# Optimization experiments

Measured on AMD Instinct MI355X. Metric: run time of the kernel, lower is better.

Reference implementation:

```python
"""One inference step (1 layer) of a hybrid decoder whose layer runs two token mixers as
parallel head groups (Hymba-style) followed by a SwiGLU FFN, with sandwich RMSNorm.

Mixer head groups, all reading the same pre-normed input through ONE combined input projection:
  A) multi-scale retention (RetNet): 4 heads, per-head decay gamma_h = 1 - 2^(-5-h), rotary q/k,
     chunkwise-recurrent form (chunk 128), per-head RMS group norm, swish output gate.
  B) multi-scale causal pooling (PoolFormer): 4 channel groups, trailing-window means over 2/4/8/16
     positions (cumulative-sum form) minus the token, per-group linear map, per-channel scale.
The two group outputs are concatenated and mapped by ONE output projection.

Inputs:
  x_prompt   (BATCH, SEQ, D_MODEL)           positions 0..SEQ-1, fresh sequences
  x_sample   (DEC_BATCH, DEC_SEQ, D_MODEL)   positions PAST_LEN..PAST_LEN+DEC_SEQ-1
  state_ret  (DEC_BATCH, RET_HEADS, RET_DK, RET_DV)  retention recurrent state after PAST_LEN tokens
  state_pool (DEC_BATCH, POOL_BUF, POOL_WIDTH)       last POOL_BUF (=15) pooling-mixer input rows
  weights (see setup_inputs)
Outputs (tuple):
  y_prompt          (BATCH, SEQ, D_MODEL)
  y_sample          (DEC_BATCH, DEC_SEQ, D_MODEL)
  new_ret_prompt    (BATCH, RET_HEADS, RET_DK, RET_DV)
  new_pool_prompt   (BATCH, POOL_BUF, POOL_WIDTH)
  new_ret_sample    (DEC_BATCH, RET_HEADS, RET_DK, RET_DV)
  new_pool_sample   (DEC_BATCH, POOL_BUF, POOL_WIDTH)
"""
import math
import jax, jax.numpy as jnp
from jax import lax

D_MODEL = 2048
BATCH = 4
SEQ = 2048
DEPTH = 1
DEC_BATCH = 128
DEC_SEQ = 8
PAST_LEN = 16384

MIX_WIDTH = D_MODEL
RET_HEADS = 4
RET_DK = 256
RET_DV = 256
RET_WIDTH = RET_HEADS * RET_DV
RET_CHUNK = 128
ROPE_BASE = 10000.0
POOL_WINDOWS = (2, 4, 8, 16)
POOL_GROUPS = len(POOL_WINDOWS)
POOL_WIDTH = MIX_WIDTH - RET_WIDTH
POOL_GC = POOL_WIDTH // POOL_GROUPS
POOL_BUF = max(POOL_WINDOWS) - 1
D_FF = int(math.ceil(8 * D_MODEL / 3 / 256) * 256)
IN_WIDTH = 2 * RET_HEADS * RET_DK + 2 * RET_WIDTH + POOL_WIDTH
EPS = 1e-6


def rms_norm(x, w):
    xf = x.astype(jnp.float32)
    y = xf * lax.rsqrt(jnp.mean(xf * xf, axis=-1, keepdims=True) + EPS)
    return (y * w.astype(jnp.float32)).astype(x.dtype)


def rope(x, pos):
    d = x.shape[-1]
    inv_freq = 1.0 / (ROPE_BASE ** (jnp.arange(0, d, 2, dtype=jnp.float32) / d))
    ang = pos[:, None] * inv_freq[None, :]
    cos = jnp.cos(ang)[None, :, None, :]
    sin = jnp.sin(ang)[None, :, None, :]
    x1, x2 = x[..., : d // 2], x[..., d // 2:]
    return jnp.concatenate([x1 * cos - x2 * sin, x2 * cos + x1 * sin], axis=-1)


def retention_chunk(S, qkv, log_gamma):
    q, k, v = qkv
    C = q.shape[2]
    idx = jnp.arange(C, dtype=jnp.float32)
    diff = idx[:, None] - idx[None, :]
    lg = log_gamma[:, None, None]
    decay = jnp.where(diff[None] >= 0, jnp.exp(jnp.maximum(diff[None], 0.0) * lg), 0.0)
    scores = jnp.einsum('bhid,bhjd->bhij', q, k) * decay[None]
    o_inner = jnp.einsum('bhij,bhje->bhie', scores, v)
    q_dec = jnp.exp((idx[None, :] + 1.0) * log_gamma[:, None])
    o_cross = jnp.einsum('bhid,bhde->bhie', q, S) * q_dec[None, :, :, None]
    k_dec = jnp.exp((C - 1.0 - idx[None, :]) * log_gamma[:, None])
    S_new = jnp.exp(C * log_gamma)[None, :, None, None] * S + jnp.einsum(
        'bhjd,bhje->bhde', k * k_dec[None, :, :, None], v)
    return S_new, o_inner + o_cross


def retention(q, k, v, S0):
    B, H, L, dk = q.shape
    dv = v.shape[-1]
    log_gamma = jnp.log(1.0 - 2.0 ** (-5.0 - jnp.arange(H, dtype=jnp.float32)))
    C = RET_CHUNK if L % RET_CHUNK == 0 else L
    n = L // C

    def to_chunks(t):
        return t.reshape(B, H, n, C, t.shape[-1]).transpose(2, 0, 1, 3, 4)

    S_fin, o = lax.scan(lambda S, c: retention_chunk(S, c, log_gamma), S0,
                        (to_chunks(q), to_chunks(k), to_chunks(v)))
    o = o.transpose(1, 2, 0, 3, 4).reshape(B, H, L, dv)
    return o, S_fin


def multiscale_pool(u, buf, start):
    B, L, _ = u.shape
    xp = jnp.concatenate([buf.astype(jnp.float32), u.astype(jnp.float32)], axis=1)
    cs = jnp.concatenate([jnp.zeros((B, 1, POOL_WIDTH), jnp.float32),
                          jnp.cumsum(xp, axis=1)], axis=1)
    pos = start + jnp.arange(L, dtype=jnp.float32)
    outs = []
    for g, w in enumerate(POOL_WINDOWS):
        sl = slice(g * POOL_GC, (g + 1) * POOL_GC)
        hi = cs[:, POOL_BUF + 1:POOL_BUF + 1 + L, sl]
        lo = cs[:, POOL_BUF + 1 - w:POOL_BUF + 1 - w + L, sl]
        cnt = jnp.minimum(pos + 1.0, float(w))[None, :, None]
        outs.append((hi - lo) / cnt)
    mean = jnp.concatenate(outs, axis=-1)
    pooled = mean - u.astype(jnp.float32)
    new_buf = xp[:, -POOL_BUF:, :]
    return pooled, new_buf


def hybrid_layer(x, S0, pool_buf, start, norm_mix_pre, norm_mix_post, w_in, ret_norm_w,
                 w_pool, pool_scale, w_out, norm_ffn_pre, norm_ffn_post, w_gate, w_up, w_down):
    B, L, _ = x.shape
    pos = start + jnp.arange(L, dtype=jnp.float32)
    h = rms_norm(x, norm_mix_pre)
    proj = h @ w_in
    o1 = RET_HEADS * RET_DK
    o2 = 2 * o1
    o3 = o2 + RET_WIDTH
    o4 = o3 + RET_WIDTH
    q = proj[..., :o1].astype(jnp.float32).reshape(B, L, RET_HEADS, RET_DK)
    k = proj[..., o1:o2].astype(jnp.float32).reshape(B, L, RET_HEADS, RET_DK)
    v = proj[..., o2:o3].astype(jnp.float32).reshape(B, L, RET_HEADS, RET_DV)
    g = proj[..., o3:o4]
    u = proj[..., o4:]
    q = rope(q, pos)
    k = rope(k, pos) * (RET_DK ** -0.5)
    o, S_new = retention(q.transpose(0, 2, 1, 3), k.transpose(0, 2, 1, 3),
                         v.transpose(0, 2, 1, 3), S0.astype(jnp.float32))
    o = o.transpose(0, 2, 1, 3)
    o = o * lax.rsqrt(jnp.mean(o * o, axis=-1, keepdims=True) + EPS)
    o = o * ret_norm_w.astype(jnp.float32).reshape(RET_HEADS, RET_DV)
    ret_out = (jax.nn.silu(g.astype(jnp.float32)) * o.reshape(B, L, RET_WIDTH)).astype(x.dtype)

    pooled, new_buf = multiscale_pool(u, pool_buf, start)
    pooled = pooled.astype(x.dtype).reshape(B, L, POOL_GROUPS, POOL_GC)
    pool_out = jnp.einsum('blgc,gcd->blgd', pooled, w_pool).reshape(B, L, POOL_WIDTH) * pool_scale

    mix = jnp.concatenate([ret_out, pool_out.astype(x.dtype)], axis=-1) @ w_out
    x = x + rms_norm(mix, norm_mix_post)
    hf = rms_norm(x, norm_ffn_pre)
    ff = (jax.nn.silu(hf @ w_gate) * (hf @ w_up)) @ w_down
    x = x + rms_norm(ff, norm_ffn_post)
    return x, S_new, new_buf


def setup_inputs(seed: int = 0) -> dict:
    key = jax.random.key(seed)
    ks = jax.random.split(key, 20)
    f32 = jnp.float32

    def nrm(k, shape, scale):
        return jax.random.normal(k, shape, f32) * scale

    return {
        "x_prompt": nrm(ks[0], (BATCH, SEQ, D_MODEL), 1.0),
        "x_sample": nrm(ks[1], (DEC_BATCH, DEC_SEQ, D_MODEL), 1.0),
        "state_ret": nrm(ks[2], (DEC_BATCH, RET_HEADS, RET_DK, RET_DV), 0.1),
        "state_pool": nrm(ks[3], (DEC_BATCH, POOL_BUF, POOL_WIDTH), 1.0),
        "norm_mix_pre": 1.0 + nrm(ks[4], (D_MODEL,), 0.02),
        "norm_mix_post": 1.0 + nrm(ks[5], (D_MODEL,), 0.02),
        "w_in": nrm(ks[6], (D_MODEL, IN_WIDTH), D_MODEL ** -0.5),
        "ret_norm_w": 1.0 + nrm(ks[7], (RET_WIDTH,), 0.02),
        "w_pool": nrm(ks[8], (POOL_GROUPS, POOL_GC, POOL_GC), POOL_GC ** -0.5),
        "pool_scale": 1.0 + nrm(ks[9], (POOL_WIDTH,), 0.02),
        "w_out": nrm(ks[10], (MIX_WIDTH, D_MODEL), MIX_WIDTH ** -0.5),
        "norm_ffn_pre": 1.0 + nrm(ks[11], (D_MODEL,), 0.02),
        "norm_ffn_post": 1.0 + nrm(ks[12], (D_MODEL,), 0.02),
        "w_gate": nrm(ks[13], (D_MODEL, D_FF), D_MODEL ** -0.5),
        "w_up": nrm(ks[14], (D_MODEL, D_FF), D_MODEL ** -0.5),
        "w_down": nrm(ks[15], (D_FF, D_MODEL), D_FF ** -0.5),
    }


def reference(x_prompt, x_sample, state_ret, state_pool, norm_mix_pre, norm_mix_post, w_in,
              ret_norm_w, w_pool, pool_scale, w_out, norm_ffn_pre, norm_ffn_post,
              w_gate, w_up, w_down):
    weights = (norm_mix_pre, norm_mix_post, w_in, ret_norm_w, w_pool, pool_scale, w_out,
               norm_ffn_pre, norm_ffn_post, w_gate, w_up, w_down)
    yp = x_prompt
    Sp = jnp.zeros((BATCH, RET_HEADS, RET_DK, RET_DV), jnp.float32)
    bp = jnp.zeros((BATCH, POOL_BUF, POOL_WIDTH), x_prompt.dtype)
    for _ in range(DEPTH):
        yp, Sp, bp = hybrid_layer(yp, Sp, bp, 0.0, *weights)
    ys = x_sample
    Ss, bs = state_ret, state_pool
    for _ in range(DEPTH):
        ys, Ss, bs = hybrid_layer(ys, Ss, bs, float(PAST_LEN), *weights)
    new_ret_prompt = Sp.astype(x_prompt.dtype)
    new_pool_prompt = bp.astype(x_prompt.dtype)
    new_ret_sample = Ss.astype(state_ret.dtype)
    new_pool_sample = bs.astype(state_pool.dtype)
    return (yp, ys, new_ret_prompt, new_pool_prompt, new_ret_sample, new_pool_sample)
```

## Files before the change

kernel.hip:

```cpp
#include <hip/hip_runtime.h>
#include <hip/hip_cooperative_groups.h>
#include <cstdio>
#include <cstdint>
namespace cg = cooperative_groups;

#ifndef MK_N_LAUNCHES
#define MK_N_LAUNCHES 1
#endif

#define GAS __attribute__((address_space(1)))
#define LAS __attribute__((address_space(3)))
typedef unsigned short bf16_t;
typedef short bf16x8 __attribute__((ext_vector_type(8)));
typedef float f32x2 __attribute__((ext_vector_type(2)));
typedef float f32x4 __attribute__((ext_vector_type(4)));
typedef float f32x16 __attribute__((ext_vector_type(16)));
typedef unsigned u32x2 __attribute__((ext_vector_type(2)));
typedef unsigned u32x4 __attribute__((ext_vector_type(4)));

constexpr int D = 2048, MP = 8192, MS = 1024, M = MP + MS, SEQ = 2048;
constexpr int INW = 5120, DFF = 5632, NGU = 2 * DFF;
constexpr int PLD = 256;
constexpr size_t PTILE = (size_t)9216 * 256;
constexpr int NPOS = 2048 + 8;
constexpr float EPS = 1e-6f;
constexpr int NWAVES = 8, NTHR = 512;

constexpr size_t O_Y = 0, O_RETP = (size_t)M * D, O_POOLP = O_RETP + 4 * 4 * 65536, O_RETS = O_POOLP + 4 * 15 * 1024, O_POOLS = O_RETS + (size_t)128 * 4 * 65536, O_END = O_POOLS + 128 * 15 * 1024;

constexpr size_t MiB = 1u << 20;
constexpr size_t WS_CTL = 0, CTL_ZERO_BYTES = 1 * MiB;
constexpr size_t CTL_MS_OFF = 16384, CTL_MS_BYTES = 16384;
constexpr size_t WS_CS = 1 * MiB;
constexpr size_t WS_WPOOL = 4 * MiB;
constexpr size_t WS_WIN = 8 * MiB;
constexpr size_t WS_WOUT = 28 * MiB;
constexpr size_t WS_WGU = 36 * MiB;
constexpr size_t WS_WD = 80 * MiB;
constexpr size_t WS_H = 102 * MiB;
constexpr size_t WS_PROJ = 138 * MiB;
constexpr size_t WS_MIX = 228 * MiB;
constexpr size_t WS_UT = 264 * MiB;
constexpr size_t WS_SCT = 296 * MiB;
constexpr size_t WS_POOLED = 328 * MiB;
constexpr size_t WS_MO = 346 * MiB;
constexpr size_t WS_HID = 138 * MiB;
constexpr size_t WS_FF = 382 * MiB;
constexpr size_t WS_PART3 = 264 * MiB;
constexpr size_t WS_PART5 = 296 * MiB;
#ifndef SPLIT_MODE
#define SPLIT_MODE 1
#endif
constexpr size_t WS_END = 418 * MiB;
static_assert(WS_HID + (size_t)M * DFF * 2 <= WS_UT, "hid overlay");

constexpr int CW_BAR = 4096;
constexpr int LDS_BYTES = 147456;
constexpr int RING_BYTES = 131072, MISC_OFF = RING_BYTES + 320, ARG_OFF = RING_BYTES + 512;

__device__ __forceinline__ unsigned f2bf(float f) { unsigned u = __builtin_bit_cast(unsigned, f); return (u + 0x7fffu + ((u >> 16) & 1u)) >> 16; }
__device__ __forceinline__ unsigned cvt_pk_bf16(float lo, float hi) { unsigned r; asm volatile("v_cvt_pk_bf16_f32 %0, %1, %2" : "=v"(r) : "v"(lo), "v"(hi)); return r; }
__device__ __forceinline__ unsigned pk2(float lo, float hi) { unsigned r; asm("v_cvt_pk_bf16_f32 %0, %1, %2" : "=v"(r) : "v"(lo), "v"(hi)); return r; }
__device__ __forceinline__ float bflo(unsigned w) { return __builtin_bit_cast(float, w << 16); }
__device__ __forceinline__ float bfhi(unsigned w) { return __builtin_bit_cast(float, w & 0xffff0000u); }
__device__ __forceinline__ float bf2f(bf16_t b) { return __builtin_bit_cast(float, (unsigned)b << 16); }
__device__ __forceinline__ float wave_sum(float v) {
#pragma unroll
    for (int o = 1; o < 64; o <<= 1) v += __shfl_xor(v, o);
    return v;
}
__device__ __forceinline__ float silu(float x) { return x * __builtin_amdgcn_rcpf(1.0f + __builtin_amdgcn_exp2f(-1.4426950408889634f * x)); }
__device__ __forceinline__ float lg2gamma(int h) { return h == 0 ? -0.04580368961312479f : h == 1 ? -0.02272007650008353f : h == 2 ? -0.011315313227834146f : -0.005646563141142063f; }
#define LDS_WAIT() asm volatile("s_waitcnt lgkmcnt(0)" ::: "memory")
__device__ __forceinline__ int opaque(int x) { asm volatile("" : "+v"(x)); return x; }

namespace pg8 {
constexpr int BM = 256, BK = 64, HALF = 128, HTB = HALF * BK * 2, STAGE_BYTES = 8 * HTB, NXCD = 8, WGM = 8;
__host__ __device__ __forceinline__ int lds_byte(int r, int c) { const int st = (r >> 4) * 2 + (c >> 5), rr = r & 15, cc = c & 31, ob = rr * 64 + cc * 2; return st * 1024 + (ob ^ (((ob >> 9) & 1) << 5)); }
__host__ __device__ __forceinline__ void stage_rc(int b, int& R, int& C) { const int st = b / 1024, sb = b % 1024, swz = sb ^ (((sb >> 9) & 1) << 5); R = (st >> 1) * 16 + swz / 64; C = (st & 1) * 32 + (swz % 64) / 2; }
__host__ __device__ __forceinline__ int perm32(int rho) { const int n = rho >> 4, i = rho & 15; return 8 * (i >> 2) + 4 * n + (i & 3); }

struct Unit { int pm, pn, kt0, nkt, role; };
struct Gemm { const bf16_t* A; const bf16_t* Bt; int lda, ldb, K, a_pn_col; };
struct HybridOrder {
    int nM, nN, nwg, G, c, Rs, P, n32, q, mode;
    __device__ void init(int nM_, int nN_, int K, int G_, int c_, int Rs_, int mode_ = 0) {
        mode = mode_; nM = nM_; nN = nN_; nwg = nM * nN; G = G_; c = c_; Rs = Rs_; P = K / (2 * BK); n32 = G / NXCD; q = nwg / NXCD;
    }
    __device__ void tile(int wgid, Unit& u) const {
        const int nig = WGM * nN, gid = wgid / nig, fm = gid * WGM, gsz = (nM - fm) < WGM ? (nM - fm) : WGM;
        u.pm = fm + ((wgid % nig) % gsz); u.pn = (wgid % nig) / gsz;
    }
    __device__ bool next(int i, Unit& u) const {
        const int x = c % NXCD, j = c / NXCD;
        if (mode == 1) {
            if (i == 0) { u.pm = 8 * (x >> 1) + (j & 7); u.pn = 4 * (x & 1) + (j >> 3); u.kt0 = 0; u.nkt = 2 * P; u.role = 0; return true; }
            if (i == 1) { u.pm = 32 + (j >> 3); u.pn = j & 7; const int lo = x * P / 8, hi = (x + 1) * P / 8; u.kt0 = 2 * lo; u.nkt = 2 * (hi - lo); u.role = 3; return true; }
            return false;
        }
        if (i >= Rs || i * n32 + j >= q) return false;
        tile(x * q + i * n32 + j, u); u.kt0 = 0; u.nkt = 2 * P; u.role = 0; return true;
    }
};
struct SkBuf { bf16_t* part; };

template <class Epi>
__device__ __forceinline__ void gemm_phase(LAS unsigned char* lds, const Gemm g, const HybridOrder& S, const Epi& E, const SkBuf sk) {
    const int tid = threadIdx.x, wid = __builtin_amdgcn_readfirstlane(tid >> 6), lane = tid & 63, wr = wid >> 2, wc = wid & 3, fr = lane & 15, fq = lane >> 4;
    unsigned voffA[2], voffB[2];
#pragma unroll
    for (int i = 0; i < 2; ++i) { int R, C; stage_rc(tid * 16 + i * 8192, R, C); const int Rb = (R & ~31) + perm32(R & 31);
        voffA[i] = (unsigned)(R * g.lda + C) * 2u; voffB[i] = (unsigned)(Rb * g.ldb + C) * 2u; }
    const size_t kstep = (size_t)(BK * 2);
    const size_t hstepA = (size_t)HALF * g.lda * 2, hstepB = (size_t)HALF * g.ldb * 2;
    const unsigned ldsw = (unsigned)wid * 1024u;
    const int aoff = lds_byte(wr * 64 + fr, fq * 8), boff = lds_byte(wc * 32 + fr, fq * 8);
#define PG8_UA(u) ((const char*)g.A + ((size_t)(u).pm * BM * g.lda + (size_t)(u).pn * g.a_pn_col + (size_t)(u).kt0 * BK) * 2)
#define PG8_UB(u) ((const char*)g.Bt + ((size_t)(u).pn * BM * g.ldb + (size_t)(u).kt0 * BK) * 2)
#define PG8_SA(b, h) (((b) * 2 + (h)) * HTB)
#define PG8_SB(b, h) ((4 + (b) * 2 + (h)) * HTB)
#define PG8_STAGE(bufoff, gbase, voff) do { _Pragma("unroll") for (int _i = 0; _i < 2; ++_i) \
        __builtin_amdgcn_global_load_lds((const unsigned*)((const char*)(gbase) + (voff)[_i]), (LAS unsigned*)(lds + (bufoff) + ldsw + _i * 8192), 16, 0, 0); } while (0)
#define PG8_LDA(dst, b, h) do { _Pragma("unroll") for (int m = 0; m < 4; ++m) _Pragma("unroll") for (int k = 0; k < 2; ++k) dst[m][k] = *(const LAS bf16x8*)(lds + PG8_SA(b, h) + aoff + m * 2048 + k * 1024); } while (0)
#define PG8_LDB(dst, b, h) do { _Pragma("unroll") for (int n = 0; n < 2; ++n) _Pragma("unroll") for (int k = 0; k < 2; ++k) dst[n][k] = *(const LAS bf16x8*)(lds + PG8_SB(b, h) + boff + n * 2048 + k * 1024); } while (0)
#define PG8_MMA(ai, bj, At, Bt) do { __builtin_amdgcn_s_setprio(1); _Pragma("unroll") for (int m = 0; m < 4; ++m) _Pragma("unroll") for (int n = 0; n < 2; ++n) _Pragma("unroll") for (int k = 0; k < 2; ++k) \
        acc[ai][bj][m][n] = __builtin_amdgcn_mfma_f32_16x16x32_bf16(Bt[n][k], At[m][k], acc[ai][bj][m][n], 0, 0, 0); __builtin_amdgcn_s_setprio(0); } while (0)
#define PG8_WAIT_V(n) asm volatile("s_waitcnt vmcnt(" #n ")" ::: "memory")
#define PG8_WAIT_L(n) asm volatile("s_waitcnt lgkmcnt(" #n ")" ::: "memory")
#define PG8_BAR __builtin_amdgcn_s_barrier()
#define PG8_SCHED __builtin_amdgcn_sched_barrier(0)
    Unit cur, nxt; int ui = 0;
    if (!S.next(0, cur)) return;
    f32x4 acc[2][2][4][2];
#pragma unroll
    for (int a = 0; a < 2; ++a)
#pragma unroll
        for (int b = 0; b < 2; ++b)
#pragma unroll
            for (int m = 0; m < 4; ++m)
#pragma unroll
                for (int n = 0; n < 2; ++n) acc[a][b][m][n] = (f32x4){0.f, 0.f, 0.f, 0.f};
    bf16x8 At[4][2], B0[2][2], B1[2][2];
    const char* cA = PG8_UA(cur); const char* cB = PG8_UB(cur);
    PG8_STAGE(PG8_SB(0, 0), cB, voffB); PG8_STAGE(PG8_SB(0, 1), cB + hstepB, voffB); PG8_STAGE(PG8_SA(0, 0), cA, voffA); PG8_STAGE(PG8_SA(0, 1), cA + hstepA, voffA);
    if (wr == 1) PG8_BAR;
    PG8_WAIT_V(2); PG8_BAR;
    PG8_STAGE(PG8_SB(1, 0), cB + kstep, voffB); PG8_STAGE(PG8_SA(1, 0), cA + kstep, voffA); PG8_STAGE(PG8_SB(1, 1), cB + hstepB + kstep, voffB);
    PG8_WAIT_V(6); PG8_BAR;
    for (;;) {
        const bool has_next = S.next(ui + 1, nxt);
        const char* nA = has_next ? PG8_UA(nxt) : cA; const char* nB = has_next ? PG8_UB(nxt) : cB;
        const int nt = cur.nkt;
        for (int t = 0; t < nt; t += 2) {
            const bool last = (t == nt - 2);
            const char* a1 = cA + (size_t)(t + 1) * kstep;
            const char* a2 = last ? nA : cA + (size_t)(t + 2) * kstep; const char* b2 = last ? nB : cB + (size_t)(t + 2) * kstep;
            const char* a3 = a2 + kstep; const char* b3 = b2 + kstep;
            PG8_LDB(B0, 0, 0); PG8_LDB(B1, 0, 1); PG8_SCHED; PG8_LDA(At, 0, 0); PG8_STAGE(PG8_SA(1, 1), a1 + hstepA, voffA);
            PG8_WAIT_V(8); PG8_WAIT_L(0); PG8_BAR; PG8_MMA(0, 0, At, B0); PG8_MMA(0, 1, At, B1); PG8_BAR; PG8_SCHED;
            PG8_LDA(At, 0, 1); PG8_STAGE(PG8_SB(0, 0), b2, voffB); PG8_STAGE(PG8_SB(0, 1), b2 + hstepB, voffB); PG8_STAGE(PG8_SA(0, 0), a2, voffA);
            PG8_WAIT_V(8); PG8_WAIT_L(0); PG8_BAR; PG8_MMA(1, 0, At, B0); PG8_MMA(1, 1, At, B1); PG8_BAR; PG8_SCHED;
            PG8_LDB(B0, 1, 0); PG8_LDB(B1, 1, 1); PG8_SCHED; PG8_LDA(At, 1, 0); PG8_STAGE(PG8_SA(0, 1), a2 + hstepA, voffA);
            PG8_WAIT_V(8); PG8_WAIT_L(0); PG8_BAR; PG8_MMA(0, 0, At, B0); PG8_MMA(0, 1, At, B1); PG8_BAR; PG8_SCHED;
            PG8_LDA(At, 1, 1); PG8_STAGE(PG8_SB(1, 0), b3, voffB); PG8_STAGE(PG8_SB(1, 1), b3 + hstepB, voffB); PG8_STAGE(PG8_SA(1, 0), a3, voffA);
            PG8_WAIT_V(8); PG8_WAIT_L(0); PG8_BAR; PG8_MMA(1, 0, At, B0); PG8_MMA(1, 1, At, B1); PG8_BAR; PG8_SCHED;
        }
        if (wr == 0) PG8_BAR;
        if (cur.role == 3) {
            bf16_t* O = sk.part + (size_t)(S.c % NXCD) * 1024 * 2048;
            const int row0 = (cur.pm - 32) * BM + wr * 64 + fr, col0 = cur.pn * BM + wc * 32 + 8 * fq;
#pragma unroll
            for (int ai = 0; ai < 2; ++ai)
#pragma unroll
                for (int m = 0; m < 4; ++m) {
                    bf16_t* rp = O + (size_t)(row0 + ai * HALF + m * 16) * 2048 + col0;
#pragma unroll
                    for (int bj = 0; bj < 2; ++bj) {
                        u32x4 wv; wv.x = cvt_pk_bf16(acc[ai][bj][m][0][0], acc[ai][bj][m][0][1]); wv.y = cvt_pk_bf16(acc[ai][bj][m][0][2], acc[ai][bj][m][0][3]);
                        wv.z = cvt_pk_bf16(acc[ai][bj][m][1][0], acc[ai][bj][m][1][1]); wv.w = cvt_pk_bf16(acc[ai][bj][m][1][2], acc[ai][bj][m][1][3]);
                        *(GAS u32x4*)(rp + bj * HALF) = wv;
                    }
                }
        } else {
            E(acc, cur, wr, wc, fr, fq);
        }
        if (!has_next) break;
#pragma unroll
        for (int a = 0; a < 2; ++a)
#pragma unroll
            for (int b = 0; b < 2; ++b)
#pragma unroll
                for (int m = 0; m < 4; ++m)
#pragma unroll
                    for (int n = 0; n < 2; ++n) acc[a][b][m][n] = (f32x4){0.f, 0.f, 0.f, 0.f};
        cur = nxt; cA = nA; cB = nB; ++ui;
        if (wr == 1) PG8_BAR;
    }
    PG8_WAIT_V(0);
    PG8_BAR;
#undef PG8_UA
#undef PG8_UB
#undef PG8_SA
#undef PG8_SB
#undef PG8_STAGE
#undef PG8_LDA
#undef PG8_LDB
#undef PG8_MMA
#undef PG8_WAIT_V
#undef PG8_WAIT_L
#undef PG8_BAR
#undef PG8_SCHED
}

__device__ __forceinline__ void st8(bf16_t* p, const f32x4 v0, const f32x4 v1) {
    u32x4 w; w.x = cvt_pk_bf16(v0[0], v0[1]); w.y = cvt_pk_bf16(v0[2], v0[3]); w.z = cvt_pk_bf16(v1[0], v1[1]); w.w = cvt_pk_bf16(v1[2], v1[3]);
    *(GAS u32x4*)p = w;
}
struct EpiProj {
    bf16_t* P; const float* cs;
    __device__ __forceinline__ void operator()(const f32x4 (&acc)[2][2][4][2], const Unit& u, int wr, int wc, int fr, int fq) const {
        const int row0 = u.pm * BM + wr * 64 + fr, type = u.pn >> 2, cl = wc * 32 + 8 * fq;
        bf16_t* Pt = P + (size_t)u.pn * PTILE + cl;
        if (type <= 1) {
            const float sc = type == 1 ? 0.0625f : 1.0f;
            const GAS f32x4* tb = (const GAS f32x4*)cs + (size_t)(cl >> 3) * 4 * NPOS;
#pragma unroll
            for (int ai = 0; ai < 2; ++ai) {
                u32x4 res[4][2];
                f32x4 tt[4][4];
#pragma unroll
                for (int m = 0; m < 4; ++m) { const int row = row0 + ai * HALF + m * 16; const int pidx = row < MP ? (row & (SEQ - 1)) : SEQ + ((row - MP) & 7);
#pragma unroll
                    for (int q = 0; q < 4; ++q) tt[m][q] = tb[(size_t)q * NPOS + pidx]; }
#pragma unroll
                for (int m = 0; m < 4; ++m) {
                    const f32x4 t0 = tt[m][0], t1 = tt[m][1], t2 = tt[m][2], t3 = tt[m][3];
                    const f32x4 x1a = acc[ai][0][m][0], x1b = acc[ai][0][m][1], x2a = acc[ai][1][m][0], x2b = acc[ai][1][m][1];
                    f32x4 o1a, o1b, o2a, o2b;
                    o1a[0] = (x1a[0] * t0[0] - x2a[0] * t0[1]) * sc; o2a[0] = (x2a[0] * t0[0] + x1a[0] * t0[1]) * sc;
                    o1a[1] = (x1a[1] * t0[2] - x2a[1] * t0[3]) * sc; o2a[1] = (x2a[1] * t0[2] + x1a[1] * t0[3]) * sc;
                    o1a[2] = (x1a[2] * t1[0] - x2a[2] * t1[1]) * sc; o2a[2] = (x2a[2] * t1[0] + x1a[2] * t1[1]) * sc;
                    o1a[3] = (x1a[3] * t1[2] - x2a[3] * t1[3]) * sc; o2a[3] = (x2a[3] * t1[2] + x1a[3] * t1[3]) * sc;
                    o1b[0] = (x1b[0] * t2[0] - x2b[0] * t2[1]) * sc; o2b[0] = (x2b[0] * t2[0] + x1b[0] * t2[1]) * sc;
                    o1b[1] = (x1b[1] * t2[2] - x2b[1] * t2[3]) * sc; o2b[1] = (x2b[1] * t2[2] + x1b[1] * t2[3]) * sc;
                    o1b[2] = (x1b[2] * t3[0] - x2b[2] * t3[1]) * sc; o2b[2] = (x2b[2] * t3[0] + x1b[2] * t3[1]) * sc;
                    o1b[3] = (x1b[3] * t3[2] - x2b[3] * t3[3]) * sc; o2b[3] = (x2b[3] * t3[2] + x1b[3] * t3[3]) * sc;
                    u32x4 w1, w2;
                    w1.x = cvt_pk_bf16(o1a[0], o1a[1]); w1.y = cvt_pk_bf16(o1a[2], o1a[3]); w1.z = cvt_pk_bf16(o1b[0], o1b[1]); w1.w = cvt_pk_bf16(o1b[2], o1b[3]);
                    w2.x = cvt_pk_bf16(o2a[0], o2a[1]); w2.y = cvt_pk_bf16(o2a[2], o2a[3]); w2.z = cvt_pk_bf16(o2b[0], o2b[1]); w2.w = cvt_pk_bf16(o2b[2], o2b[3]);
                    res[m][0] = w1; res[m][1] = w2;
                }
                asm volatile("" ::: "memory");
#pragma unroll
                for (int m = 0; m < 4; ++m) {
                    bf16_t* rp = Pt + (size_t)(row0 + ai * HALF + m * 16) * PLD;
                    *(GAS u32x4*)rp = res[m][0]; *(GAS u32x4*)(rp + HALF) = res[m][1];
                }
                asm volatile("" ::: "memory");
            }
        } else {
            const bool act = type == 3;
#pragma unroll
            for (int ai = 0; ai < 2; ++ai)
#pragma unroll
                for (int m = 0; m < 4; ++m) {
                    bf16_t* rp = Pt + (size_t)(row0 + ai * HALF + m * 16) * PLD;
#pragma unroll
                    for (int bj = 0; bj < 2; ++bj) {
                        f32x4 v0 = acc[ai][bj][m][0], v1 = acc[ai][bj][m][1];
                        if (act) {
#pragma unroll
                            for (int i = 0; i < 4; ++i) { v0[i] = silu(v0[i]); v1[i] = silu(v1[i]); }
                        }
                        st8(rp + bj * HALF, v0, v1);
                    }
                }
        }
    }
};
struct EpiPlain {
    bf16_t* O; int ldc, coff; const float* scale;
    __device__ __forceinline__ void operator()(const f32x4 (&acc)[2][2][4][2], const Unit& u, int wr, int wc, int fr, int fq) const {
        const int row0 = u.pm * BM + wr * 64 + fr, cl = wc * 32 + 8 * fq, col0 = u.pn * BM + cl;
        f32x4 s[2][2];
#pragma unroll
        for (int bj = 0; bj < 2; ++bj)
#pragma unroll
            for (int n = 0; n < 2; ++n) s[bj][n] = scale ? *(const GAS f32x4*)(scale + col0 + bj * HALF + 4 * n) : (f32x4){1.f, 1.f, 1.f, 1.f};
#pragma unroll
        for (int ai = 0; ai < 2; ++ai)
#pragma unroll
            for (int m = 0; m < 4; ++m) {
                bf16_t* rp = O + (size_t)(row0 + ai * HALF + m * 16) * ldc + coff + col0;
#pragma unroll
                for (int bj = 0; bj < 2; ++bj) st8(rp + bj * HALF, acc[ai][bj][m][0] * s[bj][0], acc[ai][bj][m][1] * s[bj][1]);
            }
    }
};
struct EpiGU {
    bf16_t* Hd;
    __device__ __forceinline__ void operator()(const f32x4 (&acc)[2][2][4][2], const Unit& u, int wr, int wc, int fr, int fq) const {
        const int row0 = u.pm * BM + wr * 64 + fr, cl = wc * 32 + 8 * fq, col0 = u.pn * HALF + cl;
#pragma unroll
        for (int ai = 0; ai < 2; ++ai)
#pragma unroll
            for (int m = 0; m < 4; ++m) {
                f32x4 v0, v1;
#pragma unroll
                for (int i = 0; i < 4; ++i) { v0[i] = silu(acc[ai][0][m][0][i]) * acc[ai][1][m][0][i]; v1[i] = silu(acc[ai][0][m][1][i]) * acc[ai][1][m][1][i]; }
                st8(Hd + (size_t)(row0 + ai * HALF + m * 16) * DFF + col0, v0, v1);
            }
    }
};
}

#define XB_TMO      128
#define XB_XCNT(j)  (256  + 64 * (j))
#define XB_XSUB(j)  (1280 + 64 * (j))
#define XB_XGEN(j)  (2304 + 64 * (j))
#define XB_TOP      3328
#define XB_TOPGEN   3392
#define XCD_BAR_WORDS 3456
#define XB_SPIN_CAP (1u << 18)
__device__ __forceinline__ unsigned xb_ld(unsigned* p)              { return __hip_atomic_load(p, __ATOMIC_RELAXED, __HIP_MEMORY_SCOPE_AGENT); }
__device__ __forceinline__ unsigned xb_add(unsigned* p, unsigned v) { return __hip_atomic_fetch_add(p, v, __ATOMIC_RELAXED, __HIP_MEMORY_SCOPE_AGENT); }
__device__ __forceinline__ unsigned xb_xcc_id() { return (unsigned)__builtin_amdgcn_s_getreg((3 << 11) | 20) & 0xFu; }
#define XB_SPIN(cond, bar) do { unsigned _sp = 0; while (cond) { __builtin_amdgcn_s_sleep(1); \
    if ((++_sp & 255u) == 0u) { if (xb_ld(&(bar)[XB_TMO])) break; if (_sp > XB_SPIN_CAP) { atomicAdd(&(bar)[XB_TMO], 1u); break; } } } } while (0)
__device__ __forceinline__ void xcd_barrier_post(unsigned* bar) {
    if (threadIdx.x == 0) (void)xb_add(&bar[XB_XCNT(xb_xcc_id())], 1u);
}
__device__ __forceinline__ void xcd_barrier_complete(unsigned* bar, unsigned x, unsigned& nloc, unsigned& nx) {
    const unsigned G = gridDim.x * gridDim.y * gridDim.z;
    unsigned sum, cnt, mine, sp = 0u;
    for (;;) {
        sum = 0u; cnt = 0u; mine = 0u;
#pragma unroll
        for (unsigned j = 0; j < 16; ++j) { const unsigned c = xb_ld(&bar[XB_XCNT(j)]); sum += c; cnt += (c > 0u) ? 1u : 0u; mine = (j == x) ? c : mine; }
        if (sum == G) break;
        __builtin_amdgcn_s_sleep(1);
        if ((++sp & 255u) == 0u) { if (xb_ld(&bar[XB_TMO])) break; if (sp > XB_SPIN_CAP) { atomicAdd(&bar[XB_TMO], 1u); break; } }
    }
    nloc = mine > 0u ? mine : 1u; nx = cnt > 0u ? cnt : 1u;
}
__device__ __forceinline__ void xcd_barrier(unsigned* bar, volatile LAS unsigned* st) {
    asm volatile("s_waitcnt vmcnt(0)" ::: "memory");
    __syncthreads();
    if (threadIdx.x == 0) {
        const unsigned x = xb_xcc_id();
        __builtin_amdgcn_s_waitcnt(0);
        unsigned nloc = st[0], nx = st[1];
        if (nloc == 0u) { xcd_barrier_complete(bar, x, nloc, nx); st[0] = nloc; st[1] = nx; }
        const unsigned old = xb_add(&bar[XB_XSUB(x)], 1u);
        const unsigned gen = old / nloc;
        if (old + 1u == (gen + 1u) * nloc) {
            __builtin_amdgcn_fence(__ATOMIC_RELEASE, "agent");
            asm volatile("s_waitcnt vmcnt(0)" ::: "memory");
            const unsigned og = xb_add(&bar[XB_TOP], 1u);
            const unsigned tg = og / nx;
            if (og + 1u == (tg + 1u) * nx) xb_add(&bar[XB_TOPGEN], 1u);
            else XB_SPIN(xb_ld(&bar[XB_TOPGEN]) == tg, bar);
            __builtin_amdgcn_fence(__ATOMIC_ACQUIRE, "agent");
            xb_add(&bar[XB_XGEN(x)], 1u);
            asm volatile("s_waitcnt vmcnt(0)" ::: "memory");
        } else {
            XB_SPIN(xb_ld(&bar[XB_XGEN(x)]) == gen, bar);
            __builtin_amdgcn_fence(__ATOMIC_ACQUIRE, "agent");
            asm volatile("s_waitcnt vmcnt(0)" ::: "memory");
        }
    }
    __syncthreads();
}

struct Args { const float* in[16]; float* out; unsigned char* ws; int ph_lo, ph_hi, use_cg, pad; };

struct Frame {
    LAS unsigned char* lds;
    int tid, lane, wave, vcu, G;
};
__device__ __forceinline__ const float* ldarg(const Frame& F, int k) {
    const volatile LAS unsigned* p = (const volatile LAS unsigned*)(F.lds + ARG_OFF) + 2 * k;
    const unsigned lo = __builtin_amdgcn_readfirstlane(p[0]), hi = __builtin_amdgcn_readfirstlane(p[1]);
    return (const float*)(((unsigned long long)hi << 32) | lo);
}
#define AIN(k) ldarg(F, (k))
#define AOUT ((float*)ldarg(F, 16))
#define AWS ((unsigned char*)ldarg(F, 17))

struct TrItem { const float* W; bf16_t* WT; int K, N, mode, k0, n0; };
constexpr int TR_IN = (D / 64) * (INW / 256), TR_OUT = (D / 64) * (D / 256), TR_G = (D / 64) * (DFF / 256), TR_D = (DFF / 64) * (D / 256);
struct P0Ptrs { const float *w_in, *w_out, *w_gate, *w_up, *w_down, *w_pool; unsigned char* ws; };
__device__ __forceinline__ TrItem p0_decode(const P0Ptrs& a, unsigned char* ws, int it) {
    TrItem t; int r = it, nblk;
    if (r < TR_IN) { t.W = a.w_in; t.WT = (bf16_t*)(ws + WS_WIN); t.K = D; t.N = INW; t.mode = 0; }
    else if ((r -= TR_IN) < TR_OUT) { t.W = a.w_out; t.WT = (bf16_t*)(ws + WS_WOUT); t.K = D; t.N = D; t.mode = 0; }
    else if ((r -= TR_OUT) < 16) { const int g = r >> 2; r &= 3; t.W = a.w_pool + (size_t)g * 65536; t.WT = (bf16_t*)(ws + WS_WPOOL) + (size_t)g * 65536; t.K = 256; t.N = 256; t.mode = 0; }
    else if ((r -= 16) < TR_G) { t.W = a.w_gate; t.WT = (bf16_t*)(ws + WS_WGU); t.K = D; t.N = DFF; t.mode = 1; }
    else if ((r -= TR_G) < TR_G) { t.W = a.w_up; t.WT = (bf16_t*)(ws + WS_WGU); t.K = D; t.N = DFF; t.mode = 2; }
    else { r -= TR_G; t.W = a.w_down; t.WT = (bf16_t*)(ws + WS_WD); t.K = DFF; t.N = D; t.mode = 0; }
    nblk = t.N >> 8; t.k0 = 64 * (r / nblk); t.n0 = 256 * (r % nblk);
    return t;
}
constexpr int P0_NITEMS = TR_IN + TR_OUT + 16 + 2 * TR_G + TR_D;
constexpr int TR_B = TR_IN + TR_OUT + 16 + 2 * TR_G, TR_C = P0_NITEMS;
#ifndef TR_P1_ITEMS
#define TR_P1_ITEMS 800
#endif
constexpr int TR_A = TR_B - TR_P1_ITEMS;
__device__ __forceinline__ void p0_transposes(Frame& F, int it_begin, int it_end, int worker, int nworkers) {
    P0Ptrs a; a.w_in = AIN(6); a.w_out = AIN(10); a.w_gate = AIN(13); a.w_up = AIN(14); a.w_down = AIN(15); a.w_pool = AIN(8); a.ws = AWS;
    unsigned char* ws = a.ws;
    LAS float* buf = (LAS float*)F.lds;
    const int w = F.wave, l = opaque(F.lane);
#define TR_LOAD(V, T) do { _Pragma("unroll") for (int i = 0; i < 8; ++i) V[i] = *(const GAS f32x4*)((T).W + (size_t)((T).k0 + 8 * w + i) * (T).N + (T).n0 + 4 * l); } while (0)
#define TR_STEP(V, CUR) do { \
        _Pragma("unroll") for (int i = 0; i < 8; ++i) *(LAS f32x4*)(buf + (8 * w + i) * 260 + ((4 * l) ^ (4 * (w & 7)))) = V[i]; \
        __syncthreads(); \
        const TrItem cur_ = (CUR); \
        const int nit_ = it + 2 * nworkers; \
        if (nit_ < it_end) { (CUR) = p0_decode(a, ws, nit_); TR_LOAD(V, (CUR)); } \
        const int ko = l & 7; \
        _Pragma("unroll") for (int sidx = 0; sidx < 4; ++sidx) { \
            const int nl = 32 * w + 8 * sidx + (l >> 3), n = cur_.n0 + nl; \
            const LAS float* p = buf + (8 * ko) * 260 + (nl ^ (4 * ko)); \
            u32x4 o; o.x = pk2(p[0], p[260]); o.y = pk2(p[2 * 260], p[3 * 260]); o.z = pk2(p[4 * 260], p[5 * 260]); o.w = pk2(p[6 * 260], p[7 * 260]); \
            const int row = cur_.mode == 0 ? n : (256 * (n >> 7) + (n & 127) + (cur_.mode == 2 ? 128 : 0)); \
            *(GAS u32x4*)(cur_.WT + (size_t)row * cur_.K + cur_.k0 + 8 * ko) = o; } \
        __syncthreads(); } while (0)
    int it = it_begin + worker;
    if (it >= it_end) return;
    TrItem tA = p0_decode(a, ws, it), tB = tA;
    f32x4 vA[8], vB[8];
    TR_LOAD(vA, tA);
    if (it + nworkers < it_end) { tB = p0_decode(a, ws, it + nworkers); TR_LOAD(vB, tB); }
    for (;;) {
        TR_STEP(vA, tA);
        it += nworkers; if (it >= it_end) break;
        TR_STEP(vB, tB);
        it += nworkers; if (it >= it_end) break;
    }
#undef TR_LOAD
#undef TR_STEP
}
__device__ __forceinline__ void rms_row_to_bf16(const float* xrow, const f32x4 (&ww)[8], bf16_t* orow, int lane) {
    const GAS f32x4* xr = (const GAS f32x4*)xrow + lane;
    f32x4 v[8]; float s = 0.f;
#pragma unroll
    for (int j = 0; j < 8; ++j) { v[j] = xr[64 * j]; s += (v[j].x * v[j].x + v[j].y * v[j].y) + (v[j].z * v[j].z + v[j].w * v[j].w); }
    const float rstd = 1.0f / sqrtf(wave_sum(s) * (1.f / D) + EPS);
    GAS u32x2* o8 = (GAS u32x2*)orow + lane;
#pragma unroll
    for (int j = 0; j < 8; ++j) { u32x2 o; o.x = pk2(v[j].x * rstd * ww[j].x, v[j].y * rstd * ww[j].y); o.y = pk2(v[j].z * rstd * ww[j].z, v[j].w * rstd * ww[j].w); o8[64 * j] = o; }
}
__device__ __forceinline__ const float* xrow_ptr(const float* xp, const float* xs, int m) { return m < MP ? xp + (size_t)m * D : xs + (size_t)(m - MP) * D; }

__device__ __forceinline__ void p0_prologue(Frame& F) {
    p0_transposes(F, 0, TR_A, F.vcu, F.G);
    unsigned char* ws = AWS;
    const int gw = F.vcu * NWAVES + F.wave, NGW = F.G * NWAVES;
    const float* xp_ = AIN(0); const float* xs_ = AIN(1); const float* nw_ = AIN(4);
    f32x4 ww0[8];
#pragma unroll
    for (int j = 0; j < 8; ++j) ww0[j] = *((const GAS f32x4*)nw_ + F.lane + 64 * j);
    for (int m = gw; m < M; m += NGW) rms_row_to_bf16(xrow_ptr(xp_, xs_, m), ww0, (bf16_t*)(ws + WS_H) + (size_t)m * D, F.lane);
    float* cs = (float*)(ws + WS_CS);
    for (int idx = F.vcu * NTHR + F.tid; idx < NPOS * 128; idx += F.G * NTHR) {
        const int p = idx >> 7, j = idx & 127;
        double r = 0.930572040929699, inv = 1.0;
#pragma unroll
        for (int b = 0; b < 7; ++b) { if ((j >> b) & 1) inv *= r; r *= r; }
        const float invf = (float)inv;
        const float pos = (float)(p < SEQ ? p : 16384 + (p - SEQ));
        const float ang = pos * invf;
        double t = (double)ang * 0.15915494309189535; t -= __builtin_rint(t);
        const float tf = (float)t;
        f32x2 o; o.x = __builtin_amdgcn_cosf(tf); o.y = __builtin_amdgcn_sinf(tf);
        *(f32x2*)(cs + ((size_t)(((j >> 3) * 4 + ((j & 7) >> 1)) * NPOS + p)) * 4 + (j & 1) * 2) = o;
    }
}

__device__ __forceinline__ unsigned toff(int r, int c16, int RB) { return (unsigned)(r * RB + ((((c16 & ~15) | ((c16 ^ r ^ (r >> 4)) & 15))) << 4)); }
#define MFMA32(a, b, c) __builtin_amdgcn_mfma_f32_32x32x16_bf16((a), (b), (c), 0, 0, 0)
__device__ __forceinline__ int crow(int reg, int h) { return (reg & 3) + 8 * (reg >> 2) + 4 * h; }
__device__ __forceinline__ bf16x8 frag(const LAS unsigned char* tile, int r, int c16, int RB) { return *(const LAS bf16x8*)(tile + toff(r, c16, RB)); }

__device__ __forceinline__ void load_nat128(LAS unsigned char* dst, const bf16_t* src, int ld, int tid) {
    tid = opaque(tid);
    u32x4 v[4];
#pragma unroll
    for (int it = 0; it < 4; ++it) { const int idx = tid + it * NTHR, r = idx >> 4, c = idx & 15; v[it] = *(const GAS u32x4*)(src + (size_t)r * ld + c * 8); }
#pragma unroll
    for (int it = 0; it < 4; ++it) { const int idx = tid + it * NTHR, r = idx >> 4, c = idx & 15; *(LAS u32x4*)(dst + toff(r, c, 256)) = v[it]; }
}
template <bool SCALE>
__device__ __forceinline__ void load_tr(LAS unsigned char* dst, const bf16_t* src, int ld, int tid, float sc_a, float sc_b) {
    tid = opaque(tid);
#pragma unroll
    for (int it = 0; it < 4; ++it) {
        const int T = it * NTHR + tid, ch_lo = T & 15, pp = (T >> 4) & 3, half = (T >> 6) & 1, quad = T >> 7;
        const int pair = 4 * quad + pp, chunk = 16 * half + ch_lo, j0 = 2 * pair, d0 = 8 * chunk;
        const u32x4 a = *(const GAS u32x4*)(src + (size_t)j0 * ld + d0), b = *(const GAS u32x4*)(src + (size_t)(j0 + 1) * ld + d0);
        float s0 = 1.f, s1 = 1.f;
        if (SCALE) { s0 = __builtin_amdgcn_exp2f(sc_a * (sc_b - (float)j0)); s1 = __builtin_amdgcn_exp2f(sc_a * (sc_b - (float)(j0 + 1))); }
#pragma unroll
        for (int i = 0; i < 8; ++i) {
            const unsigned wa = a[i >> 1], wb = b[i >> 1];
            unsigned w;
            if (SCALE) { const float fa = ((i & 1) ? bfhi(wa) : bflo(wa)) * s0, fb = ((i & 1) ? bfhi(wb) : bflo(wb)) * s1; w = pk2(fa, fb); }
            else w = (i & 1) ? ((wa >> 16) | (wb & 0xffff0000u)) : ((wa & 0xffffu) | (wb << 16));
            const int d = d0 + i;
            *(LAS unsigned*)(dst + toff(d, quad, 256) + pp * 4) = w;
        }
    }
}

__device__ __forceinline__ void u_item(Frame& F, const bf16_t* PROJ, bf16_t* UT, int item) {
    const int b = item >> 6, h = (item >> 4) & 3, c = item & 15, rows0 = b * SEQ + c * 128;
    const bf16_t* Ks = PROJ + (size_t)(4 + h) * PTILE + (size_t)rows0 * PLD; const bf16_t* Vs = Ks + 4 * PTILE;
    LAS unsigned char* KT = F.lds; LAS unsigned char* VT = F.lds + 65536;
    const float lg = lg2gamma(h);
    load_tr<true>(KT, Ks, PLD, F.tid, lg, 127.f);
    load_tr<false>(VT, Vs, PLD, F.tid, 0.f, 0.f);
    __syncthreads();
    const int w = F.wave, r = opaque(F.lane) & 31, hh = opaque(F.lane) >> 5;
    bf16_t* Up = UT + ((size_t)((b * 4 + h) * 16 + c) * 256) * 256;
#pragma unroll 1
    for (int eh = 0; eh < 2; ++eh) {
        f32x16 acc[4];
#pragma unroll
        for (int t = 0; t < 4; ++t)
#pragma unroll
            for (int i = 0; i < 16; ++i) acc[t][i] = 0.f;
#pragma unroll 1
        for (int ks = 0; ks < 8; ++ks) {
            const bf16x8 a = frag(KT, 32 * w + r, 2 * ks + hh, 256);
#pragma unroll
            for (int et = 0; et < 4; ++et) { const bf16x8 bb = frag(VT, 32 * (4 * eh + et) + r, 2 * ks + hh, 256); acc[et] = MFMA32(a, bb, acc[et]); }
        }
#pragma unroll
        for (int et = 0; et < 4; ++et)
#pragma unroll
            for (int g = 0; g < 4; ++g) {
                u32x2 o; o.x = cvt_pk_bf16(acc[et][4 * g], acc[et][4 * g + 1]); o.y = cvt_pk_bf16(acc[et][4 * g + 2], acc[et][4 * g + 3]);
                *(GAS u32x2*)(Up + (size_t)(32 * (4 * eh + et) + r) * 256 + 32 * w + 8 * g + 4 * hh) = o;
            }
    }
    __syncthreads();
}

__device__ __forceinline__ void o_item(Frame& F, const bf16_t* PROJ, const bf16_t* SCT, const float* retw, bf16_t* MIX, int item) {
    const int b = item >> 6, h = (item >> 4) & 3, c = item & 15, rows0 = b * SEQ + c * 128;
    const bf16_t* Qs = PROJ + (size_t)h * PTILE + (size_t)rows0 * PLD; const bf16_t* Ks = Qs + 4 * PTILE; const bf16_t* Vs = Qs + 8 * PTILE; const bf16_t* Gs = Qs + 12 * PTILE;
    LAS unsigned char* QF = F.lds; LAS unsigned char* KH = F.lds + 65536; LAS unsigned char* PB = F.lds + 98304; LAS unsigned char* VT = F.lds; LAS unsigned char* OB = F.lds;
    const float lg = lg2gamma(h);
    const int w = F.wave; int r = opaque(F.lane) & 31, hh = opaque(F.lane) >> 5; const int tid = opaque(F.tid);
    u32x4 qv[8], kv[4]; bf16x8 sfr[16];
#pragma unroll
    for (int it = 0; it < 8; ++it) { const int idx = tid + it * NTHR, rr = idx >> 5, cc = idx & 31; qv[it] = *(const GAS u32x4*)(Qs + (size_t)rr * PLD + cc * 8); }
#pragma unroll
    for (int it = 0; it < 4; ++it) { const int idx = tid + it * NTHR, rr = idx >> 4, cc = idx & 15; kv[it] = *(const GAS u32x4*)(Ks + (size_t)rr * PLD + cc * 8); }
    asm volatile("" ::: "memory");
    {
        const bf16_t* Sp = SCT + ((size_t)((b * 4 + h) * 16 + c) * 256) * 256 + (size_t)(32 * w + r) * 256 + 8 * hh;
#pragma unroll
        for (int ks = 0; ks < 16; ++ks) sfr[ks] = *(const GAS bf16x8*)(Sp + 16 * ks);
    }
    asm volatile("" ::: "memory");
#pragma unroll
    for (int it = 0; it < 8; ++it) { const int idx = tid + it * NTHR, rr = idx >> 5, cc = idx & 31; *(LAS u32x4*)(QF + toff(rr, cc, 512)) = qv[it]; }
#pragma unroll
    for (int it = 0; it < 4; ++it) { const int idx = tid + it * NTHR, rr = idx >> 4, cc = idx & 15; *(LAS u32x4*)(KH + toff(rr, cc, 256)) = kv[it]; }
    __syncthreads();
#pragma unroll
    for (int it = 0; it < 4; ++it) { const int idx = tid + it * NTHR, rr = idx >> 4, cc = idx & 15; kv[it] = *(const GAS u32x4*)(Ks + 128 + (size_t)rr * PLD + cc * 8); }
    const int ib_s = w >> 1, jb0 = 2 * (w & 1);
    f32x16 sc[2];
#pragma unroll
    for (int t = 0; t < 2; ++t)
#pragma unroll
        for (int i = 0; i < 16; ++i) sc[t][i] = 0.f;
    if (jb0 <= ib_s) {
#pragma unroll 1
        for (int ks = 0; ks < 8; ++ks) {
            const bf16x8 a = frag(QF, 32 * ib_s + r, 2 * ks + hh, 512);
            const bf16x8 b0 = frag(KH, 32 * jb0 + r, 2 * ks + hh, 256), b1 = frag(KH, 32 * (jb0 + 1) + r, 2 * ks + hh, 256);
            sc[0] = MFMA32(a, b0, sc[0]); sc[1] = MFMA32(a, b1, sc[1]);
        }
    }
    __syncthreads();
#pragma unroll
    for (int it = 0; it < 4; ++it) { const int idx = tid + it * NTHR, rr = idx >> 4, cc = idx & 15; *(LAS u32x4*)(KH + toff(rr, cc, 256)) = kv[it]; }
    __syncthreads();
    u32x4 va[4], vb[4];
#pragma unroll
    for (int it = 0; it < 4; ++it) {
        const int T = it * NTHR + tid, ch_lo = T & 15, pp = (T >> 4) & 3, half = (T >> 6) & 1, quad = T >> 7;
        const int pair = 4 * quad + pp, chunk = 16 * half + ch_lo, j0 = 2 * pair, d0 = 8 * chunk;
        va[it] = *(const GAS u32x4*)(Vs + (size_t)j0 * PLD + d0); vb[it] = *(const GAS u32x4*)(Vs + (size_t)(j0 + 1) * PLD + d0);
    }
    if (jb0 <= ib_s) {
#pragma unroll 1
        for (int ks = 0; ks < 8; ++ks) {
            const bf16x8 a = frag(QF, 32 * ib_s + r, 16 + 2 * ks + hh, 512);
            const bf16x8 b0 = frag(KH, 32 * jb0 + r, 2 * ks + hh, 256), b1 = frag(KH, 32 * (jb0 + 1) + r, 2 * ks + hh, 256);
            sc[0] = MFMA32(a, b0, sc[0]); sc[1] = MFMA32(a, b1, sc[1]);
        }
    }
    r = opaque(r); hh = opaque(hh);
#pragma unroll
    for (int t = 0; t < 2; ++t) {
        const int j = 32 * (jb0 + t) + r;
#pragma unroll
        for (int reg = 0; reg < 16; ++reg) {
            const int i = 32 * ib_s + crow(reg, hh);
            const float v = (i >= j) ? sc[t][reg] * __builtin_amdgcn_exp2f(lg * (float)(i - j)) : 0.f;
            *(LAS bf16_t*)(PB + toff(i, j >> 3, 256) + (j & 7) * 2) = (bf16_t)f2bf(v);
        }
    }
    f32x16 o[4];
#pragma unroll
    for (int t = 0; t < 4; ++t)
#pragma unroll
        for (int i = 0; i < 16; ++i) o[t][i] = 0.f;
    r = opaque(r); hh = opaque(hh);
#pragma unroll
    for (int ks = 0; ks < 16; ++ks) {
#pragma unroll
        for (int ib = 0; ib < 4; ++ib) { const bf16x8 a = frag(QF, 32 * ib + r, 2 * ks + hh, 512); o[ib] = MFMA32(a, sfr[ks], o[ib]); }
    }
#pragma unroll
    for (int ib = 0; ib < 4; ++ib)
#pragma unroll
        for (int reg = 0; reg < 16; ++reg) o[ib][reg] *= __builtin_amdgcn_exp2f(lg * (float)(32 * ib + crow(reg, hh) + 1));
    __syncthreads();
#pragma unroll
    for (int it = 0; it < 4; ++it) {
        const int T = it * NTHR + tid, ch_lo = T & 15, pp = (T >> 4) & 3, half = (T >> 6) & 1, quad = T >> 7;
        const int chunk = 16 * half + ch_lo, d0 = 8 * chunk;
#pragma unroll
        for (int i = 0; i < 8; ++i) {
            const unsigned wa = va[it][i >> 1], wb = vb[it][i >> 1];
            const unsigned wv = (i & 1) ? ((wa >> 16) | (wb & 0xffff0000u)) : ((wa & 0xffffu) | (wb << 16));
            *(LAS unsigned*)(VT + toff(d0 + i, quad, 256) + pp * 4) = wv;
        }
    }
    __syncthreads();
    u32x4 gv[8];
    { const int tid3 = opaque(F.tid);
#pragma unroll
      for (int it = 0; it < 8; ++it) gv[it] = *(const GAS u32x4*)(Gs + (size_t)((tid3 >> 5) + 16 * it) * PLD + (tid3 & 31) * 8); }
    r = opaque(r); hh = opaque(hh);
#pragma unroll 1
    for (int ks = 0; ks < 8; ++ks) {
        const bf16x8 bb = frag(VT, 32 * w + r, 2 * ks + hh, 256);
#pragma unroll
        for (int ib = 0; ib < 4; ++ib)
            if (ks < 2 * (ib + 1)) { const bf16x8 a = frag(PB, 32 * ib + r, 2 * ks + hh, 256); o[ib] = MFMA32(a, bb, o[ib]); }
    }
    __syncthreads();
    r = opaque(r); hh = opaque(hh);
#pragma unroll
    for (int ib = 0; ib < 4; ++ib)
#pragma unroll
        for (int reg = 0; reg < 16; ++reg) { const int i = 32 * ib + crow(reg, hh);
            *(LAS bf16_t*)(OB + i * 512 + (32 * w + r) * 2) = (bf16_t)f2bf(o[ib][reg]); }
    __syncthreads();
    {
        const int tid2 = opaque(F.tid), cc = tid2 & 31;
        const f32x4 wa = *(const GAS f32x4*)(retw + h * 256 + cc * 8), wb = *(const GAS f32x4*)(retw + h * 256 + cc * 8 + 4);
#pragma unroll
        for (int it = 0; it < 8; ++it) {
            const int i = (tid2 >> 5) + 16 * it;
            const u32x4 ov = *(const LAS u32x4*)(OB + i * 512 + cc * 16);
            float x[8];
#pragma unroll
            for (int k = 0; k < 4; ++k) { x[2 * k] = bflo(ov[k]); x[2 * k + 1] = bfhi(ov[k]); }
            float sq = 0.f;
#pragma unroll
            for (int k = 0; k < 8; ++k) sq += x[k] * x[k];
            sq += __shfl_xor(sq, 1); sq += __shfl_xor(sq, 2); sq += __shfl_xor(sq, 4); sq += __shfl_xor(sq, 8); sq += __shfl_xor(sq, 16);
            const float rstd = 1.0f / sqrtf(sq * (1.f / 256.f) + EPS);
            u32x4 res;
            res[0] = pk2(x[0] * rstd * wa[0] * bflo(gv[it][0]), x[1] * rstd * wa[1] * bfhi(gv[it][0]));
            res[1] = pk2(x[2] * rstd * wa[2] * bflo(gv[it][1]), x[3] * rstd * wa[3] * bfhi(gv[it][1]));
            res[2] = pk2(x[4] * rstd * wb[0] * bflo(gv[it][2]), x[5] * rstd * wb[1] * bfhi(gv[it][2]));
            res[3] = pk2(x[6] * rstd * wb[2] * bflo(gv[it][3]), x[7] * rstd * wb[3] * bfhi(gv[it][3]));
            *(GAS u32x4*)(MIX + (size_t)(rows0 + i) * D + h * 256 + cc * 8) = res;
        }
    }
    __syncthreads();
}

__device__ __forceinline__ void s_item(Frame& F, const bf16_t* PROJ, const float* state, const float* retw, float* newstate, bf16_t* MIX, int item) {
    const int sb = item >> 2, h = item & 3, rows0 = MP + sb * 8;
    const float lg = lg2gamma(h);
    LAS float* QK = (LAS float*)F.lds;
    LAS float* QR = (LAS float*)(F.lds + 16384);
    LAS float* KR = (LAS float*)(F.lds + 16384 + 8224);
    LAS float* SCP = (LAS float*)(F.lds + 16384 + 2 * 8224);
    LAS float* SCO = (LAS float*)(F.lds + 16384 + 2 * 8224 + 2048);
    LAS float* RED = (LAS float*)(F.lds + 40960);
    const int w = opaque(F.wave), l = opaque(F.lane), tid_o = opaque(F.tid);
    {
        const int isk = tid_o >> 8, i = (tid_o >> 5) & 7, d8 = (tid_o & 31) * 8;
        const u32x4 raw = *(const GAS u32x4*)(PROJ + (size_t)(isk * 4 + h) * PTILE + (size_t)(rows0 + i) * PLD + d8);
        float f[8];
#pragma unroll
        for (int q = 0; q < 4; ++q) { f[2 * q] = bflo(raw[q]); f[2 * q + 1] = bfhi(raw[q]); }
        const float sc = __builtin_amdgcn_exp2f(lg * (float)(isk ? 7 - i : i + 1));
        LAS float* R = isk ? KR : QR;
#pragma unroll
        for (int k = 0; k < 8; ++k) { R[i * 257 + d8 + k] = f[k]; QK[(d8 + k) * 16 + isk * 8 + i] = f[k] * sc; }
    }
    float v[8][4];
#pragma unroll
    for (int j = 0; j < 8; ++j) { const u32x2 t = *(const GAS u32x2*)(PROJ + (size_t)(8 + h) * PTILE + (size_t)(rows0 + j) * PLD + 4 * l); v[j][0] = bflo(t.x); v[j][1] = bfhi(t.x); v[j][2] = bflo(t.y); v[j][3] = bfhi(t.y); }
    __syncthreads();
    {
        const int i = l >> 3, j = l & 7; float s = 0.f;
#pragma unroll 8
        for (int d = 32 * w; d < 32 * w + 32; ++d) s += QR[i * 257 + d] * KR[j * 257 + d];
        SCP[w * 64 + l] = s;
    }
    float oacc[8][4];
#pragma unroll
    for (int i = 0; i < 8; ++i)
#pragma unroll
        for (int c = 0; c < 4; ++c) oacc[i][c] = 0.f;
    const float g8 = __builtin_amdgcn_exp2f(lg * 8.f);
    const GAS f32x4* Sp = (const GAS f32x4*)(state + ((size_t)(sb * 4 + h) * 256 + 32 * w) * 256) + l;
    GAS f32x4* Np = (GAS f32x4*)(newstate + ((size_t)(sb * 4 + h) * 256 + 32 * w) * 256) + l;
    f32x4 sA[4], sB[4];
#define S_LOAD4(dst, row0) do { const GAS f32x4* p0_ = Sp + (size_t)(row0) * 64; asm volatile("" : "+v"(p0_)); \
        _Pragma("unroll") for (int k = 0; k < 4; ++k) dst[k] = p0_[k * 64]; } while (0)
#define S_COMP4(src, row0) do { GAS f32x4* n0_ = Np + (size_t)(row0) * 64; asm volatile("" : "+v"(n0_)); \
        _Pragma("unroll") for (int k = 0; k < 4; ++k) { \
            const LAS f32x4* qk = (const LAS f32x4*)(QK + (32 * w + (row0) + k) * 16); \
            const f32x4 qa = qk[0], qb = qk[1], ka = qk[2], kb = qk[3]; f32x4 n; \
            _Pragma("unroll") for (int c = 0; c < 4; ++c) { const float sv = src[k][c]; \
                oacc[0][c] += qa[0] * sv; oacc[1][c] += qa[1] * sv; oacc[2][c] += qa[2] * sv; oacc[3][c] += qa[3] * sv; \
                oacc[4][c] += qb[0] * sv; oacc[5][c] += qb[1] * sv; oacc[6][c] += qb[2] * sv; oacc[7][c] += qb[3] * sv; \
                float t = g8 * sv; \
                t += ka[0] * v[0][c]; t += ka[1] * v[1][c]; t += ka[2] * v[2][c]; t += ka[3] * v[3][c]; \
                t += kb[0] * v[4][c]; t += kb[1] * v[5][c]; t += kb[2] * v[6][c]; t += kb[3] * v[7][c]; n[c] = t; } \
            n0_[k * 64] = n; \
            if (k & 1) asm volatile("" ::: "memory"); } } while (0)
    S_LOAD4(sA, 0);
#pragma unroll 1
    for (int h2 = 0; h2 < 4; ++h2) {
        S_LOAD4(sB, 8 * h2 + 4);
        S_COMP4(sA, 8 * h2);
        if (h2 < 3) S_LOAD4(sA, 8 * h2 + 8);
        S_COMP4(sB, 8 * h2 + 4);
    }
#undef S_LOAD4
#undef S_COMP4
#pragma unroll
    for (int i = 0; i < 8; ++i) *(LAS f32x4*)(RED + (w * 8 + i) * 256 + 4 * l) = (f32x4){oacc[i][0], oacc[i][1], oacc[i][2], oacc[i][3]};
    __syncthreads();
    if (tid_o < 64) { const int i = l >> 3, j = l & 7; float s = 0.f;
#pragma unroll
        for (int ww = 0; ww < 8; ++ww) s += SCP[ww * 64 + l];
        SCO[l] = (i >= j) ? s * __builtin_amdgcn_exp2f(lg * (float)(i - j)) : 0.f; }
    __syncthreads();
    {
        const int i = w; f32x4 tot = (f32x4){0.f, 0.f, 0.f, 0.f};
#pragma unroll
        for (int ww = 0; ww < 8; ++ww) tot += *(const LAS f32x4*)(RED + (ww * 8 + i) * 256 + 4 * l);
#pragma unroll
        for (int j = 0; j < 8; ++j) { const float s = SCO[i * 8 + j];
#pragma unroll
            for (int c = 0; c < 4; ++c) tot[c] += s * v[j][c]; }
        const float ss = wave_sum((tot[0] * tot[0] + tot[1] * tot[1]) + (tot[2] * tot[2] + tot[3] * tot[3]));
        const float rstd = 1.0f / sqrtf(ss * (1.f / 256.f) + EPS);
        const f32x4 wn = *(const GAS f32x4*)(retw + h * 256 + 4 * l);
        const u32x2 gv = *(const GAS u32x2*)(PROJ + (size_t)(12 + h) * PTILE + (size_t)(rows0 + i) * PLD + 4 * l);
        u32x2 res; res.x = pk2(tot[0] * rstd * wn[0] * bflo(gv.x), tot[1] * rstd * wn[1] * bfhi(gv.x)); res.y = pk2(tot[2] * rstd * wn[2] * bflo(gv.y), tot[3] * rstd * wn[3] * bfhi(gv.y));
        *(GAS u32x2*)(MIX + (size_t)(rows0 + i) * D + h * 256 + 4 * l) = res;
    }
    __syncthreads();
}

__device__ __forceinline__ void unpk8(const u32x4 v, float (&f)[8]) {
#pragma unroll
    for (int q = 0; q < 4; ++q) { f[2 * q] = bflo(v[q]); f[2 * q + 1] = bfhi(v[q]); }
}
template <int W>
__device__ __forceinline__ void pool_prompt_blk(const bf16_t* PROJ, bf16_t* POOLED, float* outp, int rb, int ch) {
    const int m0 = rb * 8, t0 = m0 & (SEQ - 1), bseq = m0 >> 11;
    const bf16_t* U = PROJ + (size_t)(16 + (ch >> 8)) * PTILE + (ch & 255);
    u32x4 x[W + 7];
#pragma unroll
    for (int i = 0; i < W + 7; ++i) { const int t = t0 - (W - 1) + i; const int mi = (t >= 0) ? m0 - (W - 1) + i : m0; x[i] = *(const GAS u32x4*)(U + (size_t)mi * PLD); }
#pragma unroll
    for (int i = 0; i < W - 1; ++i) { const int t = t0 - (W - 1) + i; if (t < 0) x[i] = (u32x4){0u, 0u, 0u, 0u}; }
    float sum[8];
#pragma unroll
    for (int k = 0; k < 8; ++k) sum[k] = 0.f;
#pragma unroll
    for (int i = 0; i < W - 1; ++i) { float f[8]; unpk8(x[i], f);
#pragma unroll
        for (int k = 0; k < 8; ++k) sum[k] += f[k]; }
#pragma unroll
    for (int r = 0; r < 8; ++r) {
        float cur[8]; unpk8(x[W - 1 + r], cur);
#pragma unroll
        for (int k = 0; k < 8; ++k) sum[k] += cur[k];
        const int t = t0 + r; const int cnt = (t + 1 < W) ? t + 1 : W; const float inv = 1.0f / (float)cnt;
        u32x4 o;
#pragma unroll
        for (int q = 0; q < 4; ++q) o[q] = pk2(sum[2 * q] * inv - cur[2 * q], sum[2 * q + 1] * inv - cur[2 * q + 1]);
        *(GAS u32x4*)(POOLED + (size_t)(m0 + r) * 1024 + ch) = o;
        float sub[8]; unpk8(x[r], sub);
#pragma unroll
        for (int k = 0; k < 8; ++k) sum[k] -= sub[k];
        if (t >= SEQ - 15) { float* op = outp + ((size_t)bseq * 15 + (t - (SEQ - 15))) * 1024 + ch;
            *(GAS f32x4*)op = (f32x4){cur[0], cur[1], cur[2], cur[3]}; *(GAS f32x4*)(op + 4) = (f32x4){cur[4], cur[5], cur[6], cur[7]}; }
    }
}
template <int W>
__device__ __forceinline__ void pool_sample_blk(const bf16_t* PROJ, const float* spool, bf16_t* POOLED, float* outs, int sb, int ch) {
    const bf16_t* U = PROJ + (size_t)(16 + (ch >> 8)) * PTILE + (size_t)(MP + sb * 8) * PLD + (ch & 255);
    const float* B = spool + (size_t)sb * 15 * 1024 + ch;
    f32x4 ba[W - 1], bb[W - 1]; u32x4 xn[8]; f32x4 ca[7], cb[7];
#pragma unroll
    for (int i = 0; i < W - 1; ++i) { ba[i] = *(const GAS f32x4*)(B + (size_t)(15 - (W - 1) + i) * 1024); bb[i] = *(const GAS f32x4*)(B + (size_t)(15 - (W - 1) + i) * 1024 + 4); }
#pragma unroll
    for (int r = 0; r < 8; ++r) xn[r] = *(const GAS u32x4*)(U + (size_t)r * PLD);
#pragma unroll
    for (int rr = 0; rr < 7; ++rr) { ca[rr] = *(const GAS f32x4*)(B + (size_t)(8 + rr) * 1024); cb[rr] = *(const GAS f32x4*)(B + (size_t)(8 + rr) * 1024 + 4); }
    float sum[8];
#pragma unroll
    for (int k = 0; k < 8; ++k) sum[k] = 0.f;
#pragma unroll
    for (int i = 0; i < W - 1; ++i)
#pragma unroll
        for (int q = 0; q < 4; ++q) { sum[q] += ba[i][q]; sum[4 + q] += bb[i][q]; }
    const float inv = 1.0f / (float)W;
#pragma unroll
    for (int r = 0; r < 8; ++r) {
        float cur[8]; unpk8(xn[r], cur);
#pragma unroll
        for (int k = 0; k < 8; ++k) sum[k] += cur[k];
        u32x4 o;
#pragma unroll
        for (int q = 0; q < 4; ++q) o[q] = pk2(sum[2 * q] * inv - cur[2 * q], sum[2 * q + 1] * inv - cur[2 * q + 1]);
        *(GAS u32x4*)(POOLED + (size_t)(MP + sb * 8 + r) * 1024 + ch) = o;
        if (r < W - 1) {
#pragma unroll
            for (int q = 0; q < 4; ++q) { sum[q] -= ba[r < W - 1 ? r : 0][q]; sum[4 + q] -= bb[r < W - 1 ? r : 0][q]; }
        } else { float sub[8]; unpk8(xn[r >= W - 1 ? r - (W - 1) : 0], sub);
#pragma unroll
            for (int k = 0; k < 8; ++k) sum[k] -= sub[k]; }
        float* op = outs + ((size_t)sb * 15 + 7 + r) * 1024 + ch;
        *(GAS f32x4*)op = (f32x4){cur[0], cur[1], cur[2], cur[3]}; *(GAS f32x4*)(op + 4) = (f32x4){cur[4], cur[5], cur[6], cur[7]};
    }
#pragma unroll
    for (int rr = 0; rr < 7; ++rr) { float* op = outs + ((size_t)sb * 15 + rr) * 1024 + ch; *(GAS f32x4*)op = ca[rr]; *(GAS f32x4*)(op + 4) = cb[rr]; }
}
__device__ __forceinline__ void pool_tasks(Frame& F, const bf16_t* PROJ, const float* spool, bf16_t* POOLED, float* outp, float* outs) {
    for (int gt = F.vcu * NTHR + opaque(F.tid); gt < 1024 * 128; gt += F.G * NTHR) {
        const int cgp = gt & 31, rbl = (gt >> 5) & 1, grp = (gt >> 6) & 3, rb = (gt >> 8) * 2 + rbl, ch = grp * 256 + cgp * 8;
        if (grp == 0) pool_prompt_blk<2>(PROJ, POOLED, outp, rb, ch); else if (grp == 1) pool_prompt_blk<4>(PROJ, POOLED, outp, rb, ch);
        else if (grp == 2) pool_prompt_blk<8>(PROJ, POOLED, outp, rb, ch); else pool_prompt_blk<16>(PROJ, POOLED, outp, rb, ch);
    }
    if (F.G * 64 >= 128 * 128 ? F.tid < 64 : true)
    for (int gt = (F.G * 64 >= 128 * 128) ? F.vcu * 64 + opaque(F.tid) : F.vcu * NTHR + opaque(F.tid); gt < 128 * 128; gt += (F.G * 64 >= 128 * 128) ? F.G * 64 : F.G * NTHR) {
        const int cgp = gt & 31, sbl = (gt >> 5) & 1, grp = (gt >> 6) & 3, sb = (gt >> 8) * 2 + sbl, ch = grp * 256 + cgp * 8;
        if (grp == 0) pool_sample_blk<2>(PROJ, spool, POOLED, outs, sb, ch); else if (grp == 1) pool_sample_blk<4>(PROJ, spool, POOLED, outs, sb, ch);
        else if (grp == 2) pool_sample_blk<8>(PROJ, spool, POOLED, outs, sb, ch); else pool_sample_blk<16>(PROJ, spool, POOLED, outs, sb, ch);
    }
}

__device__ __forceinline__ void load_row_bf16(const bf16_t* row, int nparts, size_t pstride, int lane, float (&f)[4][8]) {
#pragma unroll
    for (int j = 0; j < 4; ++j)
#pragma unroll
        for (int q = 0; q < 8; ++q) f[j][q] = 0.f;
    for (int p = 0; p < nparts; ++p) {
        u32x4 v[4];
#pragma unroll
        for (int j = 0; j < 4; ++j) v[j] = *(const GAS u32x4*)(row + (size_t)p * pstride + 8 * lane + 512 * j);
#pragma unroll
        for (int j = 0; j < 4; ++j)
#pragma unroll
            for (int q = 0; q < 4; ++q) { f[j][2 * q] += bflo(v[j][q]); f[j][2 * q + 1] += bfhi(v[j][q]); }
    }
}
__device__ __forceinline__ void n1_row(const float* xrow, const bf16_t* mo, int nparts, size_t pstride, const f32x4 (&wpa)[4], const f32x4 (&wpb)[4], const f32x4 (&wqa)[4], const f32x4 (&wqb)[4], bf16_t* x1row, bf16_t* hrow, int lane) {
    f32x4 xa[4], xb[4]; float s = 0.f;
#pragma unroll
    for (int j = 0; j < 4; ++j) { const int c = 8 * lane + 512 * j; xa[j] = *(const GAS f32x4*)(xrow + c); xb[j] = *(const GAS f32x4*)(xrow + c + 4); }
    float mf[4][8];
    load_row_bf16(mo, nparts, pstride, lane, mf);
#pragma unroll
    for (int j = 0; j < 4; ++j)
#pragma unroll
        for (int q = 0; q < 8; ++q) s += mf[j][q] * mf[j][q];
    const float r1 = 1.0f / sqrtf(wave_sum(s) * (1.f / D) + EPS);
    float s2 = 0.f;
#pragma unroll
    for (int j = 0; j < 4; ++j) { const int c = 8 * lane + 512 * j;
#pragma unroll
        for (int q = 0; q < 4; ++q) { xa[j][q] += mf[j][q] * r1 * wpa[j][q]; xb[j][q] += mf[j][4 + q] * r1 * wpb[j][q]; s2 += xa[j][q] * xa[j][q] + xb[j][q] * xb[j][q]; }
        { u32x4 o1; o1.x = pk2(xa[j][0], xa[j][1]); o1.y = pk2(xa[j][2], xa[j][3]); o1.z = pk2(xb[j][0], xb[j][1]); o1.w = pk2(xb[j][2], xb[j][3]); *(GAS u32x4*)(x1row + c) = o1; } }
    const float r2 = 1.0f / sqrtf(wave_sum(s2) * (1.f / D) + EPS);
#pragma unroll
    for (int j = 0; j < 4; ++j) { const int c = 8 * lane + 512 * j;
        u32x4 o; o.x = pk2(xa[j][0] * r2 * wqa[j][0], xa[j][1] * r2 * wqa[j][1]); o.y = pk2(xa[j][2] * r2 * wqa[j][2], xa[j][3] * r2 * wqa[j][3]);
        o.z = pk2(xb[j][0] * r2 * wqb[j][0], xb[j][1] * r2 * wqb[j][1]); o.w = pk2(xb[j][2] * r2 * wqb[j][2], xb[j][3] * r2 * wqb[j][3]);
        *(GAS u32x4*)(hrow + c) = o; }
}
__device__ __forceinline__ void n2_row(const bf16_t* ff, int nparts, size_t pstride, const f32x4 (&wpa)[4], const f32x4 (&wpb)[4], const bf16_t* x1row, float* yrow, int lane) {
    float s = 0.f; float ffl[4][8];
    u32x4 xv[4];
#pragma unroll
    for (int j = 0; j < 4; ++j) xv[j] = *(const GAS u32x4*)(x1row + 8 * lane + 512 * j);
    load_row_bf16(ff, nparts, pstride, lane, ffl);
#pragma unroll
    for (int j = 0; j < 4; ++j)
#pragma unroll
        for (int q = 0; q < 8; ++q) s += ffl[j][q] * ffl[j][q];
    const float r1 = 1.0f / sqrtf(wave_sum(s) * (1.f / D) + EPS);
#pragma unroll
    for (int j = 0; j < 4; ++j) { const int c = 8 * lane + 512 * j;
        f32x4 ya = (f32x4){bflo(xv[j].x), bfhi(xv[j].x), bflo(xv[j].y), bfhi(xv[j].y)}, yb = (f32x4){bflo(xv[j].z), bfhi(xv[j].z), bflo(xv[j].w), bfhi(xv[j].w)};
#pragma unroll
        for (int q = 0; q < 4; ++q) { ya[q] += ffl[j][q] * r1 * wpa[j][q]; yb[q] += ffl[j][4 + q] * r1 * wpb[j][q]; }
        *(GAS f32x4*)(yrow + c) = ya; *(GAS f32x4*)(yrow + c + 4) = yb; }
}

constexpr int NPH = 10;
__global__ void __launch_bounds__(NTHR, 2) hyb_fwd(Args args) {
    extern __shared__ __attribute__((aligned(16))) unsigned char lds[];
    Frame F;
    F.lds = (LAS unsigned char*)lds;
    F.tid = threadIdx.x; F.lane = F.tid & 63; F.wave = __builtin_amdgcn_readfirstlane(F.tid >> 6);
    F.G = gridDim.x; { const int bx = blockIdx.x; F.vcu = (F.G % 8 == 0) ? (bx % 8) * (F.G / 8) + bx / 8 : bx; }
    if (F.tid == 0) {
        volatile LAS unsigned long long* at = (volatile LAS unsigned long long*)(F.lds + ARG_OFF);
#pragma unroll
        for (int i = 0; i < 16; ++i) at[i] = (unsigned long long)args.in[i];
        at[16] = (unsigned long long)args.out; at[17] = (unsigned long long)args.ws;
    }
    const int lo = args.ph_lo, hi = args.ph_hi;
    if (F.tid < 32) ((volatile LAS unsigned*)(F.lds + MISC_OFF))[F.tid] = 0u;
    __syncthreads();
    if (args.use_cg) xcd_barrier_post((unsigned*)(AWS + WS_CTL) + CW_BAR);
    if (args.pad == 0x5a5a5a5a) cg::this_grid().sync();
#define IN(k) (lo <= (k) && (k) < hi)
#define BOTH(k) (IN(k) && IN((k) + 1))
#define GRID_BAR(k) xcd_barrier((unsigned*)(AWS + WS_CTL) + CW_BAR, (volatile LAS unsigned*)(F.lds + MISC_OFF) + 8)
#define WSP(off) ((bf16_t*)(ws + (off)))
    if (IN(0)) { p0_prologue(F); if (BOTH(0)) GRID_BAR(0); }
    if (IN(1)) {
        unsigned char* ws = AWS;
        const int jx = (int)blockIdx.x / 8, spare = F.G / 8 - 30;
        if (F.G != 256 || jx < 30) {
            const int GG = F.G == 256 ? 240 : F.G;
            pg8::Gemm g{WSP(WS_H), WSP(WS_WIN), D, D, D, 0}; pg8::HybridOrder S; S.init(M / 256, INW / 256, D, GG, (int)blockIdx.x, 3);
            pg8::EpiProj E{WSP(WS_PROJ), (const float*)(ws + WS_CS)};
            pg8::gemm_phase(F.lds, g, S, E, pg8::SkBuf{nullptr});
        } else p0_transposes(F, TR_A, TR_B, (jx - 30) * 8 + (int)blockIdx.x % 8, spare * 8);
        if (BOTH(1)) GRID_BAR(1);
    }
    if (IN(2)) {
        unsigned char* ws = AWS; float* out = AOUT;
#pragma unroll 1
        for (int step = 0; step < 2; ++step) {
            if (((step ^ F.vcu) & 1) == 0) {
                for (int it = F.vcu; it < 256; it += F.G) u_item(F, WSP(WS_PROJ), WSP(WS_UT), it);
                pool_tasks(F, WSP(WS_PROJ), AIN(3), WSP(WS_POOLED), out + O_POOLP, out + O_POOLS);
            } else {
                const float* st = AIN(2); const float* rw = AIN(7);
                for (int it = F.vcu; it < 512; it += F.G) s_item(F, WSP(WS_PROJ), st, rw, out + O_RETS, WSP(WS_MIX), it);
            }
        }
        if (BOTH(2)) GRID_BAR(2);
    }
    if (IN(3)) {
        unsigned char* ws = AWS;
        {
        float* out = AOUT; const bf16_t* UT = WSP(WS_UT); bf16_t* SCT = WSP(WS_SCT);
        int t_lo, t_hi;
        { const int jx = (int)blockIdx.x / 8, xx = (int)blockIdx.x % 8;
          if (F.G == 256) { const int slot = jx < 18 ? jx * 8 + xx : 144 + 5 * ((jx - 18) * 8 + xx), ns = jx < 18 ? 1 : 5;
              t_lo = (int)((long)slot * 131072 / 704); t_hi = (int)((long)(slot + ns) * 131072 / 704); }
          else { t_lo = (int)((long)blockIdx.x * 131072 / F.G); t_hi = (int)((long)(blockIdx.x + 1) * 131072 / F.G); } }
        for (int idx = t_lo + F.tid; idx < t_hi; idx += NTHR) {
            const int bh = idx >> 13, e = (idx >> 5) & 255, d8 = (idx & 31) * 8;
            const float g128 = __builtin_amdgcn_exp2f(lg2gamma(bh & 3) * 128.f);
            float s[8];
#pragma unroll
            for (int k = 0; k < 8; ++k) s[k] = 0.f;
            u32x4 uv[16];
#pragma unroll
            for (int c = 0; c < 16; ++c) uv[c] = *(const GAS u32x4*)(UT + ((size_t)(bh * 16 + c) * 256 + e) * 256 + d8);
#pragma unroll
            for (int c = 0; c < 16; ++c) {
                u32x4 o; o.x = pk2(s[0], s[1]); o.y = pk2(s[2], s[3]); o.z = pk2(s[4], s[5]); o.w = pk2(s[6], s[7]);
                *(GAS u32x4*)(SCT + ((size_t)(bh * 16 + c) * 256 + e) * 256 + d8) = o;
#pragma unroll
                for (int k = 0; k < 4; ++k) { s[2 * k] = g128 * s[2 * k] + bflo(uv[c][k]); s[2 * k + 1] = g128 * s[2 * k + 1] + bfhi(uv[c][k]); }
            }
            float* op = out + O_RETP + (size_t)bh * 65536 + e;
#pragma unroll
            for (int k = 0; k < 8; ++k) op[(size_t)(d8 + k) * 256] = s[k];
        }
        }
        {
            pg8::Gemm g{WSP(WS_POOLED), WSP(WS_WPOOL), 1024, 256, 256, 256}; pg8::HybridOrder S; S.init(M / 256, 4, 256, F.G, (int)blockIdx.x, 1);
            pg8::EpiPlain E{WSP(WS_MIX), D, 1024, AIN(9)};
            pg8::gemm_phase(F.lds, g, S, E, pg8::SkBuf{nullptr});
        }
        if (BOTH(3)) GRID_BAR(3);
    }
    if (IN(4)) {
        unsigned char* ws = AWS; const float* rw = AIN(7);
        for (int it = F.vcu; it < 256; it += F.G) o_item(F, WSP(WS_PROJ), WSP(WS_SCT), rw, WSP(WS_MIX), it);
        if (BOTH(4)) GRID_BAR(4);
    }
    if (IN(5)) {
        unsigned char* ws = AWS;
        pg8::Gemm g{WSP(WS_MIX), WSP(WS_WOUT), D, D, D, 0}; pg8::HybridOrder S; S.init(M / 256, D / 256, D, F.G, (int)blockIdx.x, 2, SPLIT_MODE);
        pg8::EpiPlain E{WSP(WS_MO), D, 0, nullptr};
        pg8::gemm_phase(F.lds, g, S, E, pg8::SkBuf{WSP(WS_PART3)});
        if (BOTH(5)) GRID_BAR(5);
    }
    if (IN(6)) {
        unsigned char* ws = AWS; float* out = AOUT;
        const float* xp_ = AIN(0); const float* xs_ = AIN(1); const float* w5 = AIN(5); const float* w11 = AIN(11);
        const int gw = F.vcu * NWAVES + F.wave, NGW = F.G * NWAVES;
        f32x4 wpa[4], wpb[4], wqa[4], wqb[4];
#pragma unroll
        for (int j = 0; j < 4; ++j) { const int c = 8 * F.lane + 512 * j; wpa[j] = *(const GAS f32x4*)(w5 + c); wpb[j] = *(const GAS f32x4*)(w5 + c + 4); wqa[j] = *(const GAS f32x4*)(w11 + c); wqb[j] = *(const GAS f32x4*)(w11 + c + 4); }
        for (int m = gw; m < M; m += NGW) { const bool sp = SPLIT_MODE && m >= MP;
            n1_row(xrow_ptr(xp_, xs_, m), sp ? WSP(WS_PART3) + (size_t)(m - MP) * D : WSP(WS_MO) + (size_t)m * D, sp ? 8 : 1, (size_t)1024 * 2048, wpa, wpb, wqa, wqb, WSP(WS_MO) + (size_t)m * D, WSP(WS_H) + (size_t)m * D, F.lane); }
        if (BOTH(6)) GRID_BAR(6);
    }
    if (IN(7)) {
        unsigned char* ws = AWS;
        const int jx = (int)blockIdx.x / 8;
        if (jx < 29) {
            pg8::Gemm g{WSP(WS_H), WSP(WS_WGU), D, D, D, 0}; pg8::HybridOrder S; S.init(M / 256, NGU / 256, D, 232, (int)blockIdx.x, 7);
            pg8::EpiGU E{WSP(WS_HID)};
            pg8::gemm_phase(F.lds, g, S, E, pg8::SkBuf{nullptr});
        } else p0_transposes(F, TR_B, TR_C, (jx - 29) * 8 + (int)blockIdx.x % 8, 24);
        if (BOTH(7)) GRID_BAR(7);
    }
    if (IN(8)) {
        unsigned char* ws = AWS;
        pg8::Gemm g{WSP(WS_HID), WSP(WS_WD), DFF, DFF, DFF, 0}; pg8::HybridOrder S; S.init(M / 256, D / 256, DFF, F.G, (int)blockIdx.x, 2, SPLIT_MODE);
        pg8::EpiPlain E{WSP(WS_FF), D, 0, nullptr};
        pg8::gemm_phase(F.lds, g, S, E, pg8::SkBuf{WSP(WS_PART5)});
        if (BOTH(8)) GRID_BAR(8);
    }
    if (IN(9)) {
        unsigned char* ws = AWS; float* out = AOUT; const float* w12 = AIN(12);
        const int gw = F.vcu * NWAVES + F.wave, NGW = F.G * NWAVES;
        f32x4 wpa[4], wpb[4];
#pragma unroll
        for (int j = 0; j < 4; ++j) { const int c = 8 * F.lane + 512 * j; wpa[j] = *(const GAS f32x4*)(w12 + c); wpb[j] = *(const GAS f32x4*)(w12 + c + 4); }
        for (int m = gw; m < M; m += NGW) { const bool sp = SPLIT_MODE && m >= MP;
            n2_row(sp ? WSP(WS_PART5) + (size_t)(m - MP) * D : WSP(WS_FF) + (size_t)m * D, sp ? 8 : 1, (size_t)1024 * 2048, wpa, wpb, WSP(WS_MO) + (size_t)m * D, out + O_Y + (size_t)m * D, F.lane); }
    }
#undef IN
#undef BOTH
}

extern "C" void kernel_launch(void* const* d_in, const int* in_sizes, int n_in, void* d_out, int out_size, void* d_ws, size_t ws_size, hipStream_t stream) {
    static int grid = 0;
    if (grid == 0) {
        if (n_in != 16 || (size_t)out_size != O_END || ws_size < WS_END) { fprintf(stderr, "kernel_launch: unexpected shapes: n_in %d out %d ws %zu (need %zu)\n", n_in, out_size, ws_size, (size_t)WS_END); grid = -1; return; }
        int dev = 0, cus = 0, per_cu = 0;
        if (hipGetDevice(&dev) != hipSuccess || hipDeviceGetAttribute(&cus, hipDeviceAttributeMultiprocessorCount, dev) != hipSuccess) { grid = -1; return; }
        if (hipFuncSetAttribute((const void*)hyb_fwd, hipFuncAttributeMaxDynamicSharedMemorySize, LDS_BYTES) != hipSuccess) { fprintf(stderr, "kernel_launch: hipFuncSetAttribute failed\n"); grid = -1; return; }
        if (hipOccupancyMaxActiveBlocksPerMultiprocessor(&per_cu, (const void*)hyb_fwd, NTHR, LDS_BYTES) != hipSuccess || per_cu < 1) { fprintf(stderr, "kernel_launch: occupancy query says %d\n", per_cu); per_cu = 1; }
        (void)hipGetLastError();
        grid = cus * 1;
        if (SPLIT_MODE && grid != 256) { fprintf(stderr, "kernel_launch: this build's unit schedule needs exactly 256 workgroups (got %d CUs); nothing launched\n", cus); grid = -1; return; }
        fprintf(stderr, "kernel_launch: grid %d (occupancy query %d per CU)\n", grid, per_cu);
    }
    if (grid < 0) return;
    Args a{};
    for (int i = 0; i < 16; ++i) a.in[i] = (const float*)d_in[i];
    a.out = (float*)d_out; a.ws = (unsigned char*)d_ws;
    if (hipMemsetAsync((char*)d_ws + WS_CTL + CTL_MS_OFF, 0, CTL_MS_BYTES, stream) != hipSuccess) { fprintf(stderr, "kernel_launch: memset failed\n"); return; }
    if (MK_N_LAUNCHES == 1) {
        a.ph_lo = 0; a.ph_hi = NPH; a.use_cg = 1;
        void* kargs[] = {&a};
        hipError_t e = hipLaunchCooperativeKernel((const void*)hyb_fwd, dim3(grid), dim3(NTHR), kargs, LDS_BYTES, stream);
        if (e != hipSuccess) fprintf(stderr, "kernel_launch: cooperative launch failed: %s (grid %d)\n", hipGetErrorString(e), grid);
    } else {
        for (int p = 0; p < NPH; ++p) {
            a.ph_lo = p; a.ph_hi = p + 1; a.use_cg = 0;
            hipLaunchKernelGGL(hyb_fwd, dim3(grid), dim3(NTHR), LDS_BYTES, stream, a);
        }
    }
}
```

Measured before the change: 1.124 ms.

## Fold pool map into output projection, prefetch code, retile o_item and scan layouts

The per-group pooling linear map and channel scale are folded into the output-projection weights: a scaled bf16 copy of w_pool is built in the prologue and a small GEMM premultiplies it into W_out. This removes the separate pooled GEMM from phase 3, and pooled activations are written straight into the mix buffer. Several other changes ride along. Instruction-cache prefetch loads of the kernel code are issued at kernel start, at barriers and inside the GEMM loop. The U/S chunk-state tensors get a fragment-friendly layout, and o_item's loads are reordered with register double-buffered MFMA operands and a DPP-packed P store. Non-temporal loads and stores are added, the n1/n2 row split is rebalanced, the cooperative-groups path is dropped and the transpose item count is changed. The folding changes rounding order and adds work to phase 1, and the many simultaneous changes make the net effect hard to attribute.

```diff
diff --git a/kernel.hip b/kernel.hip
--- a/kernel.hip
+++ b/kernel.hip
@@ -1,8 +1,6 @@
 #include <hip/hip_runtime.h>
-#include <hip/hip_cooperative_groups.h>
 #include <cstdio>
 #include <cstdint>
-namespace cg = cooperative_groups;
 
 #ifndef MK_N_LAUNCHES
 #define MK_N_LAUNCHES 1
@@ -33,6 +31,7 @@
 constexpr size_t CTL_MS_OFF = 16384, CTL_MS_BYTES = 16384;
 constexpr size_t WS_CS = 1 * MiB;
 constexpr size_t WS_WPOOL = 4 * MiB;
+constexpr size_t WS_WPS = 6 * MiB;
 constexpr size_t WS_WIN = 8 * MiB;
 constexpr size_t WS_WOUT = 28 * MiB;
 constexpr size_t WS_WGU = 36 * MiB;
@@ -74,6 +73,37 @@
 #define LDS_WAIT() asm volatile("s_waitcnt lgkmcnt(0)" ::: "memory")
 __device__ __forceinline__ int opaque(int x) { asm volatile("" : "+v"(x)); return x; }
 
+constexpr int CODE_SPAN = 164000;
+__device__ __forceinline__ void code_prefetch(const LAS unsigned char* lds) {
+    if (threadIdx.x >= 64) {
+        const volatile LAS unsigned* p = (const volatile LAS unsigned*)(lds + ARG_OFF) + 36;
+        const unsigned long long cb = ((unsigned long long)p[1] << 32) | p[0];
+        const unsigned o0 = (threadIdx.x - 64) * 128, o1 = o0 + 57344, o2 = o0 + 114688;
+        const unsigned long long a0 = cb + o0, a1 = cb + o1, a2 = cb + (o2 < CODE_SPAN ? o2 : CODE_SPAN - 128);
+        unsigned t0, t1, t2;
+        asm volatile("global_load_dword %0, %3, off\n\tglobal_load_dword %1, %4, off\n\tglobal_load_dword %2, %5, off\n\ts_waitcnt vmcnt(0)"
+                     : "=&v"(t0), "=&v"(t1), "=&v"(t2) : "v"(a0), "v"(a1), "v"(a2) : "memory");
+    }
+}
+__device__ __forceinline__ void code_prefetch_all(const LAS unsigned char* lds) {
+    const volatile LAS unsigned* p = (const volatile LAS unsigned*)(lds + ARG_OFF) + 36;
+    const unsigned long long cb = ((unsigned long long)p[1] << 32) | p[0];
+    const unsigned o0 = threadIdx.x * 128, o1 = o0 + 65536, o2 = o0 + 131072;
+    const unsigned long long a0 = cb + o0, a1 = cb + o1, a2 = cb + (o2 < CODE_SPAN ? o2 : CODE_SPAN - 128);
+    unsigned t0, t1, t2;
+    asm volatile("global_load_dword %0, %3, off\n\tglobal_load_dword %1, %4, off\n\tglobal_load_dword %2, %5, off\n\ts_waitcnt vmcnt(0)"
+                 : "=&v"(t0), "=&v"(t1), "=&v"(t2) : "v"(a0), "v"(a1), "v"(a2) : "memory");
+}
+__device__ __forceinline__ void code_prefetch_async(LAS unsigned char* lds) {
+    const volatile LAS unsigned* p = (const volatile LAS unsigned*)(lds + ARG_OFF) + 36;
+    const unsigned lo = __builtin_amdgcn_readfirstlane(p[0]), hi = __builtin_amdgcn_readfirstlane(p[1]);
+    const char* cb = (const char*)(((unsigned long long)hi << 32) | lo);
+    const unsigned o0 = threadIdx.x * 128, o1 = o0 + 65536, o2 = o0 + 131072;
+    LAS unsigned* dst = (LAS unsigned*)(lds + RING_BYTES + 2048 + (threadIdx.x >> 6) * 256);
+    __builtin_amdgcn_global_load_lds((const unsigned*)(cb + o0), dst, 4, 0, 0);
+    __builtin_amdgcn_global_load_lds((const unsigned*)(cb + o1), dst, 4, 0, 0);
+    __builtin_amdgcn_global_load_lds((const unsigned*)(cb + (o2 < CODE_SPAN ? o2 : CODE_SPAN - 128)), dst, 4, 0, 0);
+}
 namespace pg8 {
 constexpr int BM = 256, BK = 64, HALF = 128, HTB = HALF * BK * 2, STAGE_BYTES = 8 * HTB, NXCD = 8, WGM = 8;
 __host__ __device__ __forceinline__ int lds_byte(int r, int c) { const int st = (r >> 4) * 2 + (c >> 5), rr = r & 15, cc = c & 31, ob = rr * 64 + cc * 2; return st * 1024 + (ob ^ (((ob >> 9) & 1) << 5)); }
@@ -153,6 +183,7 @@
         const int nt = cur.nkt;
         for (int t = 0; t < nt; t += 2) {
             const bool last = (t == nt - 2);
+            if (ui == 0 && t == nt - 4) code_prefetch_async(lds);
             const char* a1 = cA + (size_t)(t + 1) * kstep;
             const char* a2 = last ? nA : cA + (size_t)(t + 2) * kstep; const char* b2 = last ? nB : cB + (size_t)(t + 2) * kstep;
             const char* a3 = a2 + kstep; const char* b3 = b2 + kstep;
@@ -343,9 +374,10 @@
     }
     nloc = mine > 0u ? mine : 1u; nx = cnt > 0u ? cnt : 1u;
 }
-__device__ __forceinline__ void xcd_barrier(unsigned* bar, volatile LAS unsigned* st) {
+__device__ __forceinline__ void xcd_barrier(unsigned* bar, volatile LAS unsigned* st, const LAS unsigned char* lds) {
     asm volatile("s_waitcnt vmcnt(0)" ::: "memory");
     __syncthreads();
+    code_prefetch(lds);
     if (threadIdx.x == 0) {
         const unsigned x = xb_xcc_id();
         __builtin_amdgcn_s_waitcnt(0);
@@ -404,7 +436,7 @@
 constexpr int P0_NITEMS = TR_IN + TR_OUT + 16 + 2 * TR_G + TR_D;
 constexpr int TR_B = TR_IN + TR_OUT + 16 + 2 * TR_G, TR_C = P0_NITEMS;
 #ifndef TR_P1_ITEMS
-#define TR_P1_ITEMS 800
+#define TR_P1_ITEMS 640
 #endif
 constexpr int TR_A = TR_B - TR_P1_ITEMS;
 __device__ __forceinline__ void p0_transposes(Frame& F, int it_begin, int it_end, int worker, int nworkers) {
@@ -412,7 +444,7 @@
     unsigned char* ws = a.ws;
     LAS float* buf = (LAS float*)F.lds;
     const int w = F.wave, l = opaque(F.lane);
-#define TR_LOAD(V, T) do { _Pragma("unroll") for (int i = 0; i < 8; ++i) V[i] = *(const GAS f32x4*)((T).W + (size_t)((T).k0 + 8 * w + i) * (T).N + (T).n0 + 4 * l); } while (0)
+#define TR_LOAD(V, T) do { _Pragma("unroll") for (int i = 0; i < 8; ++i) V[i] = __builtin_nontemporal_load((const GAS f32x4*)((T).W + (size_t)((T).k0 + 8 * w + i) * (T).N + (T).n0 + 4 * l)); } while (0)
 #define TR_STEP(V, CUR) do { \
         _Pragma("unroll") for (int i = 0; i < 8; ++i) *(LAS f32x4*)(buf + (8 * w + i) * 260 + ((4 * l) ^ (4 * (w & 7)))) = V[i]; \
         __syncthreads(); \
@@ -425,7 +457,8 @@
             const LAS float* p = buf + (8 * ko) * 260 + (nl ^ (4 * ko)); \
             u32x4 o; o.x = pk2(p[0], p[260]); o.y = pk2(p[2 * 260], p[3 * 260]); o.z = pk2(p[4 * 260], p[5 * 260]); o.w = pk2(p[6 * 260], p[7 * 260]); \
             const int row = cur_.mode == 0 ? n : (256 * (n >> 7) + (n & 127) + (cur_.mode == 2 ? 128 : 0)); \
-            *(GAS u32x4*)(cur_.WT + (size_t)row * cur_.K + cur_.k0 + 8 * ko) = o; } \
+            if (cur_.mode != 0 || cur_.K == DFF) __builtin_nontemporal_store(o, (GAS u32x4*)(cur_.WT + (size_t)row * cur_.K + cur_.k0 + 8 * ko));   \
+            else *(GAS u32x4*)(cur_.WT + (size_t)row * cur_.K + cur_.k0 + 8 * ko) = o; } \
         __syncthreads(); } while (0)
     int it = it_begin + worker;
     if (it >= it_end) return;
@@ -446,7 +479,7 @@
     const GAS f32x4* xr = (const GAS f32x4*)xrow + lane;
     f32x4 v[8]; float s = 0.f;
 #pragma unroll
-    for (int j = 0; j < 8; ++j) { v[j] = xr[64 * j]; s += (v[j].x * v[j].x + v[j].y * v[j].y) + (v[j].z * v[j].z + v[j].w * v[j].w); }
+    for (int j = 0; j < 8; ++j) { v[j] = __builtin_nontemporal_load(xr + 64 * j); s += (v[j].x * v[j].x + v[j].y * v[j].y) + (v[j].z * v[j].z + v[j].w * v[j].w); }
     const float rstd = 1.0f / sqrtf(wave_sum(s) * (1.f / D) + EPS);
     GAS u32x2* o8 = (GAS u32x2*)orow + lane;
 #pragma unroll
@@ -463,6 +496,10 @@
 #pragma unroll
     for (int j = 0; j < 8; ++j) ww0[j] = *((const GAS f32x4*)nw_ + F.lane + 64 * j);
     for (int m = gw; m < M; m += NGW) rms_row_to_bf16(xrow_ptr(xp_, xs_, m), ww0, (bf16_t*)(ws + WS_H) + (size_t)m * D, F.lane);
+    { const float* wp = AIN(8); const float* psc = AIN(9); bf16_t* wps = (bf16_t*)(ws + WS_WPS);
+      for (int idx = (F.vcu * NTHR + F.tid) * 2; idx < 4 * 65536; idx += F.G * NTHR * 2) {
+          const f32x2 v = *(const GAS f32x2*)(wp + idx); const int sc0 = 256 * (idx >> 16) + (idx & 255);
+          *(GAS unsigned*)(wps + idx) = pk2(v.x * psc[sc0], v.y * psc[sc0 + 1]); } }
     float* cs = (float*)(ws + WS_CS);
     for (int idx = F.vcu * NTHR + F.tid; idx < NPOS * 128; idx += F.G * NTHR) {
         const int p = idx >> 7, j = idx & 127;
@@ -542,52 +579,33 @@
 #pragma unroll
             for (int g = 0; g < 4; ++g) {
                 u32x2 o; o.x = cvt_pk_bf16(acc[et][4 * g], acc[et][4 * g + 1]); o.y = cvt_pk_bf16(acc[et][4 * g + 2], acc[et][4 * g + 3]);
-                *(GAS u32x2*)(Up + (size_t)(32 * (4 * eh + et) + r) * 256 + 32 * w + 8 * g + 4 * hh) = o;
+                *(GAS u32x2*)(Up + (size_t)((((4 * eh + et) * 16 + 2 * w + (g >> 1)) * 64 + (g & 1) * 32 + r) * 8 + 4 * hh)) = o;
             }
     }
     __syncthreads();
 }
 
+#define OI_SCHED __builtin_amdgcn_sched_barrier(0)
 __device__ __forceinline__ void o_item(Frame& F, const bf16_t* PROJ, const bf16_t* SCT, const float* retw, bf16_t* MIX, int item) {
     const int b = item >> 6, h = (item >> 4) & 3, c = item & 15, rows0 = b * SEQ + c * 128;
     const bf16_t* Qs = PROJ + (size_t)h * PTILE + (size_t)rows0 * PLD; const bf16_t* Ks = Qs + 4 * PTILE; const bf16_t* Vs = Qs + 8 * PTILE; const bf16_t* Gs = Qs + 12 * PTILE;
     LAS unsigned char* QF = F.lds; LAS unsigned char* KH = F.lds + 65536; LAS unsigned char* PB = F.lds + 98304; LAS unsigned char* VT = F.lds; LAS unsigned char* OB = F.lds;
     const float lg = lg2gamma(h);
     const int w = F.wave; int r = opaque(F.lane) & 31, hh = opaque(F.lane) >> 5; const int tid = opaque(F.tid);
-    u32x4 qv[8], kv[4]; bf16x8 sfr[16];
-#pragma unroll
-    for (int it = 0; it < 8; ++it) { const int idx = tid + it * NTHR, rr = idx >> 5, cc = idx & 31; qv[it] = *(const GAS u32x4*)(Qs + (size_t)rr * PLD + cc * 8); }
-#pragma unroll
-    for (int it = 0; it < 4; ++it) { const int idx = tid + it * NTHR, rr = idx >> 4, cc = idx & 15; kv[it] = *(const GAS u32x4*)(Ks + (size_t)rr * PLD + cc * 8); }
-    asm volatile("" ::: "memory");
+    u32x4 qv[8], kv[4], kw[4]; bf16x8 sfr[16];
+#pragma unroll
+    for (int it = 0; it < 8; ++it) { const int idx = tid + it * NTHR, rr = idx >> 5, cc = idx & 31; qv[it] = __builtin_nontemporal_load((const GAS u32x4*)(Qs + (size_t)rr * PLD + cc * 8)); }
+#pragma unroll
+    for (int it = 0; it < 4; ++it) { const int idx = tid + it * NTHR, rr = idx >> 4, cc = idx & 15; kv[it] = __builtin_nontemporal_load((const GAS u32x4*)(Ks + (size_t)rr * PLD + cc * 8)); }
+#pragma unroll
+    for (int it = 0; it < 4; ++it) { const int idx = tid + it * NTHR, rr = idx >> 4, cc = idx & 15; kw[it] = __builtin_nontemporal_load((const GAS u32x4*)(Ks + 128 + (size_t)rr * PLD + cc * 8)); }
     {
-        const bf16_t* Sp = SCT + ((size_t)((b * 4 + h) * 16 + c) * 256) * 256 + (size_t)(32 * w + r) * 256 + 8 * hh;
-#pragma unroll
-        for (int ks = 0; ks < 16; ++ks) sfr[ks] = *(const GAS bf16x8*)(Sp + 16 * ks);
-    }
-    asm volatile("" ::: "memory");
+        const bf16_t* Sp = SCT + ((size_t)((b * 4 + h) * 16 + c) * 256) * 256 + (size_t)(w * 1024 + hh * 32 + r) * 8;
+#pragma unroll
+        for (int ks = 0; ks < 16; ++ks) sfr[ks] = __builtin_nontemporal_load((const GAS bf16x8*)(Sp + 512 * ks));
+    }
 #pragma unroll
     for (int it = 0; it < 8; ++it) { const int idx = tid + it * NTHR, rr = idx >> 5, cc = idx & 31; *(LAS u32x4*)(QF + toff(rr, cc, 512)) = qv[it]; }
-#pragma unroll
-    for (int it = 0; it < 4; ++it) { const int idx = tid + it * NTHR, rr = idx >> 4, cc = idx & 15; *(LAS u32x4*)(KH + toff(rr, cc, 256)) = kv[it]; }
-    __syncthreads();
-#pragma unroll
-    for (int it = 0; it < 4; ++it) { const int idx = tid + it * NTHR, rr = idx >> 4, cc = idx & 15; kv[it] = *(const GAS u32x4*)(Ks + 128 + (size_t)rr * PLD + cc * 8); }
-    const int ib_s = w >> 1, jb0 = 2 * (w & 1);
-    f32x16 sc[2];
-#pragma unroll
-    for (int t = 0; t < 2; ++t)
-#pragma unroll
-        for (int i = 0; i < 16; ++i) sc[t][i] = 0.f;
-    if (jb0 <= ib_s) {
-#pragma unroll 1
-        for (int ks = 0; ks < 8; ++ks) {
-            const bf16x8 a = frag(QF, 32 * ib_s + r, 2 * ks + hh, 512);
-            const bf16x8 b0 = frag(KH, 32 * jb0 + r, 2 * ks + hh, 256), b1 = frag(KH, 32 * (jb0 + 1) + r, 2 * ks + hh, 256);
-            sc[0] = MFMA32(a, b0, sc[0]); sc[1] = MFMA32(a, b1, sc[1]);
-        }
-    }
-    __syncthreads();
 #pragma unroll
     for (int it = 0; it < 4; ++it) { const int idx = tid + it * NTHR, rr = idx >> 4, cc = idx & 15; *(LAS u32x4*)(KH + toff(rr, cc, 256)) = kv[it]; }
     __syncthreads();
@@ -596,25 +614,52 @@
     for (int it = 0; it < 4; ++it) {
         const int T = it * NTHR + tid, ch_lo = T & 15, pp = (T >> 4) & 3, half = (T >> 6) & 1, quad = T >> 7;
         const int pair = 4 * quad + pp, chunk = 16 * half + ch_lo, j0 = 2 * pair, d0 = 8 * chunk;
-        va[it] = *(const GAS u32x4*)(Vs + (size_t)j0 * PLD + d0); vb[it] = *(const GAS u32x4*)(Vs + (size_t)(j0 + 1) * PLD + d0);
-    }
-    if (jb0 <= ib_s) {
+        va[it] = __builtin_nontemporal_load((const GAS u32x4*)(Vs + (size_t)j0 * PLD + d0)); vb[it] = __builtin_nontemporal_load((const GAS u32x4*)(Vs + (size_t)(j0 + 1) * PLD + d0));
+    }
+    const int ib_s = w >> 1, jb0 = 2 * (w & 1);
+    f32x16 sc[2];
+#pragma unroll
+    for (int t = 0; t < 2; ++t)
+#pragma unroll
+        for (int i = 0; i < 16; ++i) sc[t][i] = 0.f;
 #pragma unroll 1
-        for (int ks = 0; ks < 8; ++ks) {
-            const bf16x8 a = frag(QF, 32 * ib_s + r, 16 + 2 * ks + hh, 512);
-            const bf16x8 b0 = frag(KH, 32 * jb0 + r, 2 * ks + hh, 256), b1 = frag(KH, 32 * (jb0 + 1) + r, 2 * ks + hh, 256);
-            sc[0] = MFMA32(a, b0, sc[0]); sc[1] = MFMA32(a, b1, sc[1]);
+    for (int dh = 0; dh < 2; ++dh) {
+        if (dh == 1) {
+            __syncthreads();
+#pragma unroll
+            for (int it = 0; it < 4; ++it) { const int idx = tid + it * NTHR, rr = idx >> 4, cc = idx & 15; *(LAS u32x4*)(KH + toff(rr, cc, 256)) = kw[it]; }
+            __syncthreads();
+        }
+        if (jb0 <= ib_s) {
+            const int rq = 32 * ib_s + r, rk0 = 32 * jb0 + r, rk1 = rk0 + 32, cq = 16 * dh + hh;
+            bf16x8 fa[3], fb0[3], fb1[3];
+#pragma unroll
+            for (int k = 0; k < 2; ++k) { fa[k] = frag(QF, rq, cq + 2 * k, 512); fb0[k] = frag(KH, rk0, 2 * k + hh, 256); fb1[k] = frag(KH, rk1, 2 * k + hh, 256); }
+#pragma unroll
+            for (int ks = 0; ks < 8; ++ks) {
+                if (ks + 2 < 8) { const int n = (ks + 2) % 3; fa[n] = frag(QF, rq, cq + 2 * (ks + 2), 512); fb0[n] = frag(KH, rk0, 2 * (ks + 2) + hh, 256); fb1[n] = frag(KH, rk1, 2 * (ks + 2) + hh, 256); }
+                OI_SCHED;
+                sc[0] = MFMA32(fa[ks % 3], fb0[ks % 3], sc[0]); sc[1] = MFMA32(fa[ks % 3], fb1[ks % 3], sc[1]);
+                OI_SCHED;
+            }
         }
     }
     r = opaque(r); hh = opaque(hh);
-#pragma unroll
-    for (int t = 0; t < 2; ++t) {
-        const int j = 32 * (jb0 + t) + r;
+    {
+        const int odd = r & 1, jsel = 32 * (jb0 + odd) + (r & ~1), cxs = jsel >> 3, jos = (jsel & 7) * 2;
+        float cp[2];
+#pragma unroll
+        for (int t = 0; t < 2; ++t) cp[t] = __builtin_amdgcn_exp2f(lg * (float)(32 * (ib_s - jb0 - t) - r));
 #pragma unroll
         for (int reg = 0; reg < 16; ++reg) {
-            const int i = 32 * ib_s + crow(reg, hh);
-            const float v = (i >= j) ? sc[t][reg] * __builtin_amdgcn_exp2f(lg * (float)(i - j)) : 0.f;
-            *(LAS bf16_t*)(PB + toff(i, j >> 3, 256) + (j & 7) * 2) = (bf16_t)f2bf(v);
+            const int il = crow(reg, hh), i = 32 * ib_s + il, rterm = (i ^ (i >> 4)) & 15;
+            const float rp = __builtin_amdgcn_exp2f(lg * (float)il);
+            const float v0 = (il >= 32 * (jb0 - ib_s) + r) ? sc[0][reg] * rp * cp[0] : 0.f;
+            const float v1 = (il >= 32 * (jb0 + 1 - ib_s) + r) ? sc[1][reg] * rp * cp[1] : 0.f;
+            const float send = odd ? v0 : v1;
+            const float recv = __builtin_bit_cast(float, __builtin_amdgcn_mov_dpp(__builtin_bit_cast(int, send), 0xB1, 0xf, 0xf, true));
+            const unsigned dw = odd ? pk2(recv, v1) : pk2(v0, recv);
+            *(LAS unsigned*)(PB + i * 256 + (((cxs ^ rterm) & 15) << 4) + jos) = dw;
         }
     }
     f32x16 o[4];
@@ -623,15 +668,36 @@
 #pragma unroll
         for (int i = 0; i < 16; ++i) o[t][i] = 0.f;
     r = opaque(r); hh = opaque(hh);
-#pragma unroll
-    for (int ks = 0; ks < 16; ++ks) {
-#pragma unroll
-        for (int ib = 0; ib < 4; ++ib) { const bf16x8 a = frag(QF, 32 * ib + r, 2 * ks + hh, 512); o[ib] = MFMA32(a, sfr[ks], o[ib]); }
-    }
-#pragma unroll
-    for (int ib = 0; ib < 4; ++ib)
-#pragma unroll
-        for (int reg = 0; reg < 16; ++reg) o[ib][reg] *= __builtin_amdgcn_exp2f(lg * (float)(32 * ib + crow(reg, hh) + 1));
+    {
+        bf16x8 qa[2][4];
+#pragma unroll
+        for (int ib = 0; ib < 4; ++ib) qa[0][ib] = frag(QF, 32 * ib + r, hh, 512);
+#pragma unroll
+        for (int ks = 0; ks < 16; ++ks) {
+            if (ks + 1 < 16) {
+#pragma unroll
+                for (int ib = 0; ib < 4; ++ib) qa[(ks + 1) & 1][ib] = frag(QF, 32 * ib + r, 2 * (ks + 1) + hh, 512);
+            }
+            OI_SCHED;
+#pragma unroll
+            for (int ib = 0; ib < 4; ++ib) o[ib] = MFMA32(qa[ks & 1][ib], sfr[ks], o[ib]);
+            OI_SCHED;
+        }
+    }
+    u32x4 gv[8]; f32x4 nwa, nwb;
+    { const int tid3 = opaque(F.tid);
+#pragma unroll
+      for (int it = 0; it < 8; ++it) gv[it] = __builtin_nontemporal_load((const GAS u32x4*)(Gs + (size_t)((tid3 >> 5) + 16 * it) * PLD + (tid3 & 31) * 8));
+      nwa = *(const GAS f32x4*)(retw + h * 256 + (tid3 & 31) * 8); nwb = *(const GAS f32x4*)(retw + h * 256 + (tid3 & 31) * 8 + 4); }
+    {
+        float rp[16];
+#pragma unroll
+        for (int reg = 0; reg < 16; ++reg) rp[reg] = __builtin_amdgcn_exp2f(lg * (float)(crow(reg, hh) + 1));
+#pragma unroll
+        for (int ib = 0; ib < 4; ++ib) { const float bs = __builtin_amdgcn_exp2f(lg * (float)(32 * ib));
+#pragma unroll
+            for (int reg = 0; reg < 16; ++reg) o[ib][reg] *= rp[reg] * bs; }
+    }
     __syncthreads();
 #pragma unroll
     for (int it = 0; it < 4; ++it) {
@@ -645,46 +711,70 @@
         }
     }
     __syncthreads();
-    u32x4 gv[8];
-    { const int tid3 = opaque(F.tid);
-#pragma unroll
-      for (int it = 0; it < 8; ++it) gv[it] = *(const GAS u32x4*)(Gs + (size_t)((tid3 >> 5) + 16 * it) * PLD + (tid3 & 31) * 8); }
     r = opaque(r); hh = opaque(hh);
-#pragma unroll 1
-    for (int ks = 0; ks < 8; ++ks) {
-        const bf16x8 bb = frag(VT, 32 * w + r, 2 * ks + hh, 256);
+    {
+        bf16x8 pv[2], pa[2][4];
+        pv[0] = frag(VT, 32 * w + r, hh, 256);
+#pragma unroll
+        for (int ib = 0; ib < 4; ++ib) pa[0][ib] = frag(PB, 32 * ib + r, hh, 256);
+#pragma unroll
+        for (int ks = 0; ks < 8; ++ks) {
+            if (ks + 1 < 8) {
+                pv[(ks + 1) & 1] = frag(VT, 32 * w + r, 2 * (ks + 1) + hh, 256);
+#pragma unroll
+                for (int ib = 0; ib < 4; ++ib) if (ib >= ((ks + 1) >> 1)) pa[(ks + 1) & 1][ib] = frag(PB, 32 * ib + r, 2 * (ks + 1) + hh, 256);
+            }
+            OI_SCHED;
+#pragma unroll
+            for (int ib = 0; ib < 4; ++ib) if (ib >= (ks >> 1)) o[ib] = MFMA32(pa[ks & 1][ib], pv[ks & 1], o[ib]);
+            OI_SCHED;
+        }
+    }
+    __syncthreads();
+    r = opaque(r); hh = opaque(hh);
+    {
+        const int odd = r & 1; LAS unsigned char* colp = OB + (32 * w + (r & ~1)) * 2;
 #pragma unroll
         for (int ib = 0; ib < 4; ++ib)
-            if (ks < 2 * (ib + 1)) { const bf16x8 a = frag(PB, 32 * ib + r, 2 * ks + hh, 256); o[ib] = MFMA32(a, bb, o[ib]); }
-    }
-    __syncthreads();
-    r = opaque(r); hh = opaque(hh);
-#pragma unroll
-    for (int ib = 0; ib < 4; ++ib)
-#pragma unroll
-        for (int reg = 0; reg < 16; ++reg) { const int i = 32 * ib + crow(reg, hh);
-            *(LAS bf16_t*)(OB + i * 512 + (32 * w + r) * 2) = (bf16_t)f2bf(o[ib][reg]); }
+#pragma unroll
+            for (int m = 0; m < 8; ++m) {
+                const float xa = o[ib][2 * m], xb = o[ib][2 * m + 1];
+                const float send = odd ? xa : xb;
+                const float recv = __builtin_bit_cast(float, __builtin_amdgcn_mov_dpp(__builtin_bit_cast(int, send), 0xB1, 0xf, 0xf, true));
+                const unsigned dw = odd ? pk2(recv, xb) : pk2(xa, recv);
+                const int i = 32 * ib + crow(2 * m + odd, hh);
+                *(LAS unsigned*)(colp + i * 512) = dw;
+            }
+    }
     __syncthreads();
     {
         const int tid2 = opaque(F.tid), cc = tid2 & 31;
-        const f32x4 wa = *(const GAS f32x4*)(retw + h * 256 + cc * 8), wb = *(const GAS f32x4*)(retw + h * 256 + cc * 8 + 4);
+        u32x4 ov[8]; float sq[8];
+#pragma unroll
+        for (int it = 0; it < 8; ++it) ov[it] = *(const LAS u32x4*)(OB + ((tid2 >> 5) + 16 * it) * 512 + cc * 16);
+#pragma unroll
+        for (int it = 0; it < 8; ++it) { float q = 0.f;
+#pragma unroll
+            for (int k = 0; k < 4; ++k) { const float lo = bflo(ov[it][k]), hi = bfhi(ov[it][k]); q += lo * lo + hi * hi; }
+            sq[it] = q; }
+#pragma unroll
+        for (int sh = 1; sh < 32; sh <<= 1) {
+#pragma unroll
+            for (int it = 0; it < 8; ++it) sq[it] += __shfl_xor(sq[it], sh);
+            OI_SCHED;
+        }
 #pragma unroll
         for (int it = 0; it < 8; ++it) {
             const int i = (tid2 >> 5) + 16 * it;
-            const u32x4 ov = *(const LAS u32x4*)(OB + i * 512 + cc * 16);
+            const float rstd = 1.0f / sqrtf(sq[it] * (1.f / 256.f) + EPS);
             float x[8];
 #pragma unroll
-            for (int k = 0; k < 4; ++k) { x[2 * k] = bflo(ov[k]); x[2 * k + 1] = bfhi(ov[k]); }
-            float sq = 0.f;
-#pragma unroll
-            for (int k = 0; k < 8; ++k) sq += x[k] * x[k];
-            sq += __shfl_xor(sq, 1); sq += __shfl_xor(sq, 2); sq += __shfl_xor(sq, 4); sq += __shfl_xor(sq, 8); sq += __shfl_xor(sq, 16);
-            const float rstd = 1.0f / sqrtf(sq * (1.f / 256.f) + EPS);
+            for (int k = 0; k < 4; ++k) { x[2 * k] = bflo(ov[it][k]); x[2 * k + 1] = bfhi(ov[it][k]); }
             u32x4 res;
-            res[0] = pk2(x[0] * rstd * wa[0] * bflo(gv[it][0]), x[1] * rstd * wa[1] * bfhi(gv[it][0]));
-            res[1] = pk2(x[2] * rstd * wa[2] * bflo(gv[it][1]), x[3] * rstd * wa[3] * bfhi(gv[it][1]));
-            res[2] = pk2(x[4] * rstd * wb[0] * bflo(gv[it][2]), x[5] * rstd * wb[1] * bfhi(gv[it][2]));
-            res[3] = pk2(x[6] * rstd * wb[2] * bflo(gv[it][3]), x[7] * rstd * wb[3] * bfhi(gv[it][3]));
+            res[0] = pk2(x[0] * rstd * nwa[0] * bflo(gv[it][0]), x[1] * rstd * nwa[1] * bfhi(gv[it][0]));
+            res[1] = pk2(x[2] * rstd * nwa[2] * bflo(gv[it][1]), x[3] * rstd * nwa[3] * bfhi(gv[it][1]));
+            res[2] = pk2(x[4] * rstd * nwb[0] * bflo(gv[it][2]), x[5] * rstd * nwb[1] * bfhi(gv[it][2]));
+            res[3] = pk2(x[6] * rstd * nwb[2] * bflo(gv[it][3]), x[7] * rstd * nwb[3] * bfhi(gv[it][3]));
             *(GAS u32x4*)(MIX + (size_t)(rows0 + i) * D + h * 256 + cc * 8) = res;
         }
     }
@@ -732,7 +822,7 @@
     GAS f32x4* Np = (GAS f32x4*)(newstate + ((size_t)(sb * 4 + h) * 256 + 32 * w) * 256) + l;
     f32x4 sA[4], sB[4];
 #define S_LOAD4(dst, row0) do { const GAS f32x4* p0_ = Sp + (size_t)(row0) * 64; asm volatile("" : "+v"(p0_)); \
-        _Pragma("unroll") for (int k = 0; k < 4; ++k) dst[k] = p0_[k * 64]; } while (0)
+        _Pragma("unroll") for (int k = 0; k < 4; ++k) dst[k] = __builtin_nontemporal_load(p0_ + k * 64); } while (0)
 #define S_COMP4(src, row0) do { GAS f32x4* n0_ = Np + (size_t)(row0) * 64; asm volatile("" : "+v"(n0_)); \
         _Pragma("unroll") for (int k = 0; k < 4; ++k) { \
             const LAS f32x4* qk = (const LAS f32x4*)(QK + (32 * w + (row0) + k) * 16); \
@@ -743,7 +833,7 @@
                 float t = g8 * sv; \
                 t += ka[0] * v[0][c]; t += ka[1] * v[1][c]; t += ka[2] * v[2][c]; t += ka[3] * v[3][c]; \
                 t += kb[0] * v[4][c]; t += kb[1] * v[5][c]; t += kb[2] * v[6][c]; t += kb[3] * v[7][c]; n[c] = t; } \
-            n0_[k * 64] = n; \
+            __builtin_nontemporal_store(n, n0_ + k * 64); \
             if (k & 1) asm volatile("" ::: "memory"); } } while (0)
     S_LOAD4(sA, 0);
 #pragma unroll 1
@@ -810,7 +900,7 @@
         u32x4 o;
 #pragma unroll
         for (int q = 0; q < 4; ++q) o[q] = pk2(sum[2 * q] * inv - cur[2 * q], sum[2 * q + 1] * inv - cur[2 * q + 1]);
-        *(GAS u32x4*)(POOLED + (size_t)(m0 + r) * 1024 + ch) = o;
+        *(GAS u32x4*)(POOLED + (size_t)(m0 + r) * 2048 + ch) = o;
         float sub[8]; unpk8(x[r], sub);
 #pragma unroll
         for (int k = 0; k < 8; ++k) sum[k] -= sub[k];
@@ -845,7 +935,7 @@
         u32x4 o;
 #pragma unroll
         for (int q = 0; q < 4; ++q) o[q] = pk2(sum[2 * q] * inv - cur[2 * q], sum[2 * q + 1] * inv - cur[2 * q + 1]);
-        *(GAS u32x4*)(POOLED + (size_t)(MP + sb * 8 + r) * 1024 + ch) = o;
+        *(GAS u32x4*)(POOLED + (size_t)(MP + sb * 8 + r) * 2048 + ch) = o;
         if (r < W - 1) {
 #pragma unroll
             for (int q = 0; q < 4; ++q) { sum[q] -= ba[r < W - 1 ? r : 0][q]; sum[4 + q] -= bb[r < W - 1 ? r : 0][q]; }
@@ -880,7 +970,7 @@
     for (int p = 0; p < nparts; ++p) {
         u32x4 v[4];
 #pragma unroll
-        for (int j = 0; j < 4; ++j) v[j] = *(const GAS u32x4*)(row + (size_t)p * pstride + 8 * lane + 512 * j);
+        for (int j = 0; j < 4; ++j) v[j] = __builtin_nontemporal_load((const GAS u32x4*)(row + (size_t)p * pstride + 8 * lane + 512 * j));
 #pragma unroll
         for (int j = 0; j < 4; ++j)
 #pragma unroll
@@ -890,7 +980,7 @@
 __device__ __forceinline__ void n1_row(const float* xrow, const bf16_t* mo, int nparts, size_t pstride, const f32x4 (&wpa)[4], const f32x4 (&wpb)[4], const f32x4 (&wqa)[4], const f32x4 (&wqb)[4], bf16_t* x1row, bf16_t* hrow, int lane) {
     f32x4 xa[4], xb[4]; float s = 0.f;
 #pragma unroll
-    for (int j = 0; j < 4; ++j) { const int c = 8 * lane + 512 * j; xa[j] = *(const GAS f32x4*)(xrow + c); xb[j] = *(const GAS f32x4*)(xrow + c + 4); }
+    for (int j = 0; j < 4; ++j) { const int c = 8 * lane + 512 * j; xa[j] = __builtin_nontemporal_load((const GAS f32x4*)(xrow + c)); xb[j] = __builtin_nontemporal_load((const GAS f32x4*)(xrow + c + 4)); }
     float mf[4][8];
     load_row_bf16(mo, nparts, pstride, lane, mf);
 #pragma unroll
@@ -903,7 +993,7 @@
     for (int j = 0; j < 4; ++j) { const int c = 8 * lane + 512 * j;
 #pragma unroll
         for (int q = 0; q < 4; ++q) { xa[j][q] += mf[j][q] * r1 * wpa[j][q]; xb[j][q] += mf[j][4 + q] * r1 * wpb[j][q]; s2 += xa[j][q] * xa[j][q] + xb[j][q] * xb[j][q]; }
-        { u32x4 o1; o1.x = pk2(xa[j][0], xa[j][1]); o1.y = pk2(xa[j][2], xa[j][3]); o1.z = pk2(xb[j][0], xb[j][1]); o1.w = pk2(xb[j][2], xb[j][3]); *(GAS u32x4*)(x1row + c) = o1; } }
+        { u32x4 o1; o1.x = pk2(xa[j][0], xa[j][1]); o1.y = pk2(xa[j][2], xa[j][3]); o1.z = pk2(xb[j][0], xb[j][1]); o1.w = pk2(xb[j][2], xb[j][3]); __builtin_nontemporal_store(o1, (GAS u32x4*)(x1row + c)); } }
     const float r2 = 1.0f / sqrtf(wave_sum(s2) * (1.f / D) + EPS);
 #pragma unroll
     for (int j = 0; j < 4; ++j) { const int c = 8 * lane + 512 * j;
@@ -915,7 +1005,7 @@
     float s = 0.f; float ffl[4][8];
     u32x4 xv[4];
 #pragma unroll
-    for (int j = 0; j < 4; ++j) xv[j] = *(const GAS u32x4*)(x1row + 8 * lane + 512 * j);
+    for (int j = 0; j < 4; ++j) xv[j] = __builtin_nontemporal_load((const GAS u32x4*)(x1row + 8 * lane + 512 * j));
     load_row_bf16(ff, nparts, pstride, lane, ffl);
 #pragma unroll
     for (int j = 0; j < 4; ++j)
@@ -927,12 +1017,18 @@
         f32x4 ya = (f32x4){bflo(xv[j].x), bfhi(xv[j].x), bflo(xv[j].y), bfhi(xv[j].y)}, yb = (f32x4){bflo(xv[j].z), bfhi(xv[j].z), bflo(xv[j].w), bfhi(xv[j].w)};
 #pragma unroll
         for (int q = 0; q < 4; ++q) { ya[q] += ffl[j][q] * r1 * wpa[j][q]; yb[q] += ffl[j][4 + q] * r1 * wpb[j][q]; }
-        *(GAS f32x4*)(yrow + c) = ya; *(GAS f32x4*)(yrow + c + 4) = yb; }
+        __builtin_nontemporal_store(ya, (GAS f32x4*)(yrow + c)); __builtin_nontemporal_store(yb, (GAS f32x4*)(yrow + c + 4)); }
 }
 
 constexpr int NPH = 10;
 __global__ void __launch_bounds__(NTHR, 2) hyb_fwd(Args args) {
     extern __shared__ __attribute__((aligned(16))) unsigned char lds[];
+    const unsigned long long pc0 = (unsigned long long)__builtin_amdgcn_s_getpc() & ~255ull;
+    unsigned pf0, pf1, pf2;
+    { const unsigned o0 = threadIdx.x * 128, o1 = o0 + 65536, o2 = o0 + 131072;
+      const unsigned long long a0 = pc0 + o0, a1 = pc0 + o1, a2 = pc0 + (o2 < CODE_SPAN ? o2 : CODE_SPAN - 128);
+      asm volatile("global_load_dword %0, %3, off\n\tglobal_load_dword %1, %4, off\n\tglobal_load_dword %2, %5, off"
+                   : "=&v"(pf0), "=&v"(pf1), "=&v"(pf2) : "v"(a0), "v"(a1), "v"(a2) : "memory"); }
     Frame F;
     F.lds = (LAS unsigned char*)lds;
     F.tid = threadIdx.x; F.lane = F.tid & 63; F.wave = __builtin_amdgcn_readfirstlane(F.tid >> 6);
@@ -942,15 +1038,16 @@
 #pragma unroll
         for (int i = 0; i < 16; ++i) at[i] = (unsigned long long)args.in[i];
         at[16] = (unsigned long long)args.out; at[17] = (unsigned long long)args.ws;
+        at[18] = pc0;
     }
     const int lo = args.ph_lo, hi = args.ph_hi;
     if (F.tid < 32) ((volatile LAS unsigned*)(F.lds + MISC_OFF))[F.tid] = 0u;
     __syncthreads();
     if (args.use_cg) xcd_barrier_post((unsigned*)(AWS + WS_CTL) + CW_BAR);
-    if (args.pad == 0x5a5a5a5a) cg::this_grid().sync();
+    asm volatile("s_waitcnt vmcnt(0)" :: "v"(pf0), "v"(pf1), "v"(pf2) : "memory");
 #define IN(k) (lo <= (k) && (k) < hi)
 #define BOTH(k) (IN(k) && IN((k) + 1))
-#define GRID_BAR(k) xcd_barrier((unsigned*)(AWS + WS_CTL) + CW_BAR, (volatile LAS unsigned*)(F.lds + MISC_OFF) + 8)
+#define GRID_BAR(k) xcd_barrier((unsigned*)(AWS + WS_CTL) + CW_BAR, (volatile LAS unsigned*)(F.lds + MISC_OFF) + 8, F.lds)
 #define WSP(off) ((bf16_t*)(ws + (off)))
     if (IN(0)) { p0_prologue(F); if (BOTH(0)) GRID_BAR(0); }
     if (IN(1)) {
@@ -961,16 +1058,25 @@
             pg8::Gemm g{WSP(WS_H), WSP(WS_WIN), D, D, D, 0}; pg8::HybridOrder S; S.init(M / 256, INW / 256, D, GG, (int)blockIdx.x, 3);
             pg8::EpiProj E{WSP(WS_PROJ), (const float*)(ws + WS_CS)};
             pg8::gemm_phase(F.lds, g, S, E, pg8::SkBuf{nullptr});
-        } else p0_transposes(F, TR_A, TR_B, (jx - 30) * 8 + (int)blockIdx.x % 8, spare * 8);
+        } else {
+            const int worker = (jx - 30) * 8 + (int)blockIdx.x % 8;
+            { pg8::Gemm g{WSP(WS_WOUT) + 1024, (const bf16_t*)(ws + WS_WPS), D, 256, 256, 256}; pg8::HybridOrder S; S.init(D / 256, 4, 256, spare * 8, worker, 2);
+              pg8::EpiPlain E{WSP(WS_WOUT), D, 1024, nullptr};
+              pg8::gemm_phase(F.lds, g, S, E, pg8::SkBuf{nullptr}); }
+            __syncthreads();
+            p0_transposes(F, TR_A, TR_B, worker, spare * 8);
+        }
         if (BOTH(1)) GRID_BAR(1);
     }
     if (IN(2)) {
         unsigned char* ws = AWS; float* out = AOUT;
 #pragma unroll 1
         for (int step = 0; step < 2; ++step) {
+            if (step == 1) code_prefetch_all(F.lds);
             if (((step ^ F.vcu) & 1) == 0) {
                 for (int it = F.vcu; it < 256; it += F.G) u_item(F, WSP(WS_PROJ), WSP(WS_UT), it);
-                pool_tasks(F, WSP(WS_PROJ), AIN(3), WSP(WS_POOLED), out + O_POOLP, out + O_POOLS);
+                code_prefetch_all(F.lds);
+                pool_tasks(F, WSP(WS_PROJ), AIN(3), WSP(WS_MIX) + 1024, out + O_POOLP, out + O_POOLS);
             } else {
                 const float* st = AIN(2); const float* rw = AIN(7);
                 for (int it = F.vcu; it < 512; it += F.G) s_item(F, WSP(WS_PROJ), st, rw, out + O_RETS, WSP(WS_MIX), it);
@@ -982,36 +1088,34 @@
         unsigned char* ws = AWS;
         {
         float* out = AOUT; const bf16_t* UT = WSP(WS_UT); bf16_t* SCT = WSP(WS_SCT);
-        int t_lo, t_hi;
-        { const int jx = (int)blockIdx.x / 8, xx = (int)blockIdx.x % 8;
-          if (F.G == 256) { const int slot = jx < 18 ? jx * 8 + xx : 144 + 5 * ((jx - 18) * 8 + xx), ns = jx < 18 ? 1 : 5;
-              t_lo = (int)((long)slot * 131072 / 704); t_hi = (int)((long)(slot + ns) * 131072 / 704); }
-          else { t_lo = (int)((long)blockIdx.x * 131072 / F.G); t_hi = (int)((long)(blockIdx.x + 1) * 131072 / F.G); } }
+        const int t_lo = (int)((long)blockIdx.x * 131072 / F.G), t_hi = (int)((long)(blockIdx.x + 1) * 131072 / F.G);
         for (int idx = t_lo + F.tid; idx < t_hi; idx += NTHR) {
-            const int bh = idx >> 13, e = (idx >> 5) & 255, d8 = (idx & 31) * 8;
+            const int bh = idx >> 13, pc = idx & 8191, e = 32 * (pc >> 10) + (pc & 31), d8 = 16 * ((pc >> 6) & 15) + 8 * ((pc >> 5) & 1);
             const float g128 = __builtin_amdgcn_exp2f(lg2gamma(bh & 3) * 128.f);
             float s[8];
 #pragma unroll
             for (int k = 0; k < 8; ++k) s[k] = 0.f;
             u32x4 uv[16];
 #pragma unroll
-            for (int c = 0; c < 16; ++c) uv[c] = *(const GAS u32x4*)(UT + ((size_t)(bh * 16 + c) * 256 + e) * 256 + d8);
+            for (int c = 0; c < 16; ++c) uv[c] = __builtin_nontemporal_load((const GAS u32x4*)(UT + ((size_t)(bh * 16 + c) * 8192 + pc) * 8));
 #pragma unroll
             for (int c = 0; c < 16; ++c) {
                 u32x4 o; o.x = pk2(s[0], s[1]); o.y = pk2(s[2], s[3]); o.z = pk2(s[4], s[5]); o.w = pk2(s[6], s[7]);
-                *(GAS u32x4*)(SCT + ((size_t)(bh * 16 + c) * 256 + e) * 256 + d8) = o;
+                *(GAS u32x4*)(SCT + ((size_t)(bh * 16 + c) * 8192 + pc) * 8) = o;
 #pragma unroll
                 for (int k = 0; k < 4; ++k) { s[2 * k] = g128 * s[2 * k] + bflo(uv[c][k]); s[2 * k + 1] = g128 * s[2 * k + 1] + bfhi(uv[c][k]); }
             }
             float* op = out + O_RETP + (size_t)bh * 65536 + e;
 #pragma unroll
-            for (int k = 0; k < 8; ++k) op[(size_t)(d8 + k) * 256] = s[k];
+            for (int k = 0; k < 8; ++k) __builtin_nontemporal_store(s[k], op + (size_t)(d8 + k) * 256);
         }
         }
         {
-            pg8::Gemm g{WSP(WS_POOLED), WSP(WS_WPOOL), 1024, 256, 256, 256}; pg8::HybridOrder S; S.init(M / 256, 4, 256, F.G, (int)blockIdx.x, 1);
-            pg8::EpiPlain E{WSP(WS_MIX), D, 1024, AIN(9)};
+            if (F.G != 256) {
+            pg8::Gemm g{WSP(WS_WOUT) + 1024, (const bf16_t*)(ws + WS_WPS), D, 256, 256, 256}; pg8::HybridOrder S; S.init(D / 256, 4, 256, F.G, (int)blockIdx.x, 1);
+            pg8::EpiPlain E{WSP(WS_WOUT), D, 1024, nullptr};
             pg8::gemm_phase(F.lds, g, S, E, pg8::SkBuf{nullptr});
+            }
         }
         if (BOTH(3)) GRID_BAR(3);
     }
@@ -1034,7 +1138,12 @@
         f32x4 wpa[4], wpb[4], wqa[4], wqb[4];
 #pragma unroll
         for (int j = 0; j < 4; ++j) { const int c = 8 * F.lane + 512 * j; wpa[j] = *(const GAS f32x4*)(w5 + c); wpb[j] = *(const GAS f32x4*)(w5 + c + 4); wqa[j] = *(const GAS f32x4*)(w11 + c); wqb[j] = *(const GAS f32x4*)(w11 + c + 4); }
-        for (int m = gw; m < M; m += NGW) { const bool sp = SPLIT_MODE && m >= MP;
+        const bool bal = (NGW * 4 == MP) && (NGW == 2 * (M - MP));
+        for (int k = 0; ; ++k) {
+            int m;
+            if (bal) { if (k < 4) m = gw + k * NGW; else if (k == 4 && (gw & 1)) m = MP + (gw >> 1); else break; }
+            else { m = gw + k * NGW; if (m >= M) break; }
+            const bool sp = SPLIT_MODE && m >= MP;
             n1_row(xrow_ptr(xp_, xs_, m), sp ? WSP(WS_PART3) + (size_t)(m - MP) * D : WSP(WS_MO) + (size_t)m * D, sp ? 8 : 1, (size_t)1024 * 2048, wpa, wpb, wqa, wqb, WSP(WS_MO) + (size_t)m * D, WSP(WS_H) + (size_t)m * D, F.lane); }
         if (BOTH(6)) GRID_BAR(6);
     }
@@ -1061,7 +1170,12 @@
         f32x4 wpa[4], wpb[4];
 #pragma unroll
         for (int j = 0; j < 4; ++j) { const int c = 8 * F.lane + 512 * j; wpa[j] = *(const GAS f32x4*)(w12 + c); wpb[j] = *(const GAS f32x4*)(w12 + c + 4); }
-        for (int m = gw; m < M; m += NGW) { const bool sp = SPLIT_MODE && m >= MP;
+        const bool bal = (NGW * 4 == MP) && (NGW == 2 * (M - MP));
+        for (int k = 0; ; ++k) {
+            int m;
+            if (bal) { if (k < 4) m = gw + k * NGW; else if (k == 4 && (gw & 1)) m = MP + (gw >> 1); else break; }
+            else { m = gw + k * NGW; if (m >= M) break; }
+            const bool sp = SPLIT_MODE && m >= MP;
             n2_row(sp ? WSP(WS_PART5) + (size_t)(m - MP) * D : WSP(WS_FF) + (size_t)m * D, sp ? 8 : 1, (size_t)1024 * 2048, wpa, wpb, WSP(WS_MO) + (size_t)m * D, out + O_Y + (size_t)m * D, F.lane); }
     }
 #undef IN
```

After: 980.9 us. -12.8%, faster.
